# Kernel tuning notes

Measured on AMD Instinct MI355X. Metric: run time of the kernel, lower is better.

## Reference

```python
"""Two layers of a bidirectional hybrid encoder trunk with parallel head groups.

Each layer (sandwich RMSNorm around every sub-layer):
  1. token mixing: one combined input projection feeds three parallel head groups
     (A differential attention, B LongNet-style dilated sliding-window attention,
     C multi-head latent attention). Their outputs are concatenated and passed
     through one output projection.
  2. cross-attention (4 heads) into 256 memory tokens.
  3. dense SwiGLU FFN.
Inputs:  x (BATCH, SEQ, D_MODEL) f32, mem (BATCH, 256, D_MODEL) f32,
         positions (BATCH, SEQ) int32, plus per-layer parameters stacked on a DEPTH axis.
Output:  (BATCH, SEQ, D_MODEL).
"""
import math
import jax, jax.numpy as jnp
from jax import lax
import numpy as np


D_MODEL = 1024
BATCH = 16
SEQ = 2048
DEPTH = 2

HEAD_DIM = 64
ROPE_THETA = 500000.0
ROT_DIM = HEAD_DIM // 4
NORM_EPS = 1e-6
Q_BLOCK = 128
NEG_INF = -1e30
N_NORMS = 7

A_HEADS = 4
A_QK_DIM = 64
A_V_DIM = 2 * A_QK_DIM
B_HEADS = 4
B_PATTERNS = ((128, 1), (512, 4), (2048, 16))
C_HEADS = 4
C_Q_RANK = 256
C_KV_RANK = 128
C_NOPE_DIM = 64
C_ROPE_DIM = 32
C_V_DIM = 64
MEM_LEN = 256
MEM_HEADS = 4
MEM_HEAD_DIM = 64
D_FF = -(-(8 * D_MODEL) // (3 * 256)) * 256

A_WIDTH = A_HEADS * A_V_DIM
B_WIDTH = B_HEADS * HEAD_DIM
C_WIDTH = C_HEADS * C_V_DIM
D_MIX = A_WIDTH + B_WIDTH + C_WIDTH
IN_SPLITS = (A_HEADS * 2 * A_QK_DIM, A_HEADS * 2 * A_QK_DIM, A_WIDTH,
             B_WIDTH, B_WIDTH, B_WIDTH, C_Q_RANK, C_KV_RANK, C_ROPE_DIM)
D_IN = sum(IN_SPLITS)


def rmsnorm(x, g):
    xf = x.astype(jnp.float32)
    y = xf * lax.rsqrt(jnp.mean(xf * xf, axis=-1, keepdims=True) + NORM_EPS)
    return (y * g.astype(jnp.float32)).astype(x.dtype)


def rope_tables(positions, dim):
    inv = ROPE_THETA ** (-jnp.arange(0, dim, 2, dtype=jnp.float32) / dim)
    ang = positions.astype(jnp.float32)[..., None] * inv
    return jnp.cos(ang), jnp.sin(ang)


def apply_rope(x, cos, sin):
    half = cos.shape[-1]
    shape = cos.shape[:2] + (1,) * (x.ndim - 3) + (half,)
    c = cos.reshape(shape).astype(x.dtype)
    s = sin.reshape(shape).astype(x.dtype)
    x1, x2 = x[..., :half], x[..., half:]
    return jnp.concatenate([x1 * c - x2 * s, x2 * c + x1 * s], axis=-1)


def partial_rope(x, cos, sin):
    rd = 2 * cos.shape[-1]
    return jnp.concatenate([apply_rope(x[..., :rd], cos, sin), x[..., rd:]], axis=-1)


def diff_attention(q, k, v, lam, subln_g, lam_init):
    B, S, H = q.shape[:3]
    nb = S // Q_BLOCK
    kh = k.transpose(0, 2, 3, 1, 4)
    vh = v.transpose(0, 2, 1, 3)
    qb = q.transpose(0, 2, 3, 1, 4).reshape(B, H, 2, nb, Q_BLOCK, A_QK_DIM)
    qb = qb.transpose(3, 0, 1, 2, 4, 5)
    scale = A_QK_DIM ** -0.5

    def block(q_blk):
        s = jnp.einsum('bhmqd,bhmkd->bhmqk', q_blk, kh).astype(jnp.float32) * scale
        p = jax.nn.softmax(s, axis=-1)
        w = p[:, :, 0] - lam * p[:, :, 1]
        return jnp.einsum('bhqk,bhkd->bhqd', w.astype(vh.dtype), vh)

    o = lax.map(block, qb)
    o = o.transpose(1, 0, 3, 2, 4).reshape(B, S, H, A_V_DIM)
    o = rmsnorm(o, subln_g) * (1.0 - lam_init)
    return o.reshape(B, S, H * A_V_DIM)


def dilated_branch(q, k, v, window, dilation):
    B, S, H, E = q.shape
    half = window // (2 * dilation)
    blk = half
    L = S // dilation
    Lp = -(-L // blk) * blk
    nb = Lp // blk

    def sub(t):
        return t.reshape(B, L, dilation, H, E).transpose(0, 2, 3, 1, 4)

    qs, ks, vs = sub(q), sub(k), sub(v)
    qb = jnp.pad(qs, ((0, 0), (0, 0), (0, 0), (0, Lp - L), (0, 0))).reshape(B, dilation, H, nb, blk, E)
    pad_kv = ((0, 0), (0, 0), (0, 0), (blk, Lp - L + blk), (0, 0))

    def band(t):
        tp = jnp.pad(t, pad_kv).reshape(B, dilation, H, nb + 2, blk, E)
        return jnp.concatenate([tp[:, :, :, 0:nb], tp[:, :, :, 1:nb + 1], tp[:, :, :, 2:nb + 2]], axis=4)

    kw, vw = band(ks), band(vs)
    jq = np.arange(nb)[:, None, None] * blk + np.arange(blk)[None, :, None]
    jk = (np.arange(nb)[:, None, None] - 1) * blk + np.arange(3 * blk)[None, None, :]
    valid = (np.abs(jq - jk) <= half) & (jk >= 0) & (jk < L)
    s = jnp.einsum('bdhnqe,bdhnke->bdhnqk', qb, kw).astype(jnp.float32) * (E ** -0.5)
    s = jnp.where(valid, s, NEG_INF)
    m = jnp.max(s, axis=-1, keepdims=True)
    e = jnp.exp(s - m)
    den = jnp.sum(e, axis=-1)
    o = jnp.einsum('bdhnqk,bdhnke->bdhnqe', e, vw.astype(jnp.float32)) / den[..., None]
    lse = m[..., 0] + jnp.log(den)
    o = o.reshape(B, dilation, H, Lp, E)[:, :, :, :L].transpose(0, 3, 1, 2, 4).reshape(B, S, H, E)
    lse = lse.reshape(B, dilation, H, Lp)[:, :, :, :L].transpose(0, 3, 1, 2).reshape(B, S, H)
    return o, lse


def dilated_attention(q, k, v):
    B, S, H, E = q.shape
    outs, lses = [], []
    for window, dilation in B_PATTERNS:
        o, lse = dilated_branch(q, k, v, window, dilation)
        outs.append(o)
        lses.append(lse)
    alpha = jax.nn.softmax(jnp.stack(lses, axis=0), axis=0)
    out = jnp.sum(alpha[..., None] * jnp.stack(outs, axis=0), axis=0)
    return out.astype(q.dtype).reshape(B, S, H * E)


def latent_attention(c_q, c_kv, k_rope, q_norm_g, kv_norm_g, w_q_up, w_kv_up, cos_c, sin_c):
    B, S, _ = c_q.shape
    nb = S // Q_BLOCK
    q = (rmsnorm(c_q, q_norm_g) @ w_q_up).reshape(B, S, C_HEADS, C_NOPE_DIM + C_ROPE_DIM)
    q_nope = q[..., :C_NOPE_DIM]
    q_rope = apply_rope(q[..., C_NOPE_DIM:], cos_c, sin_c)
    kv = (rmsnorm(c_kv, kv_norm_g) @ w_kv_up).reshape(B, S, C_HEADS, C_NOPE_DIM + C_V_DIM)
    kn = kv[..., :C_NOPE_DIM].transpose(0, 2, 1, 3)
    vh = kv[..., C_NOPE_DIM:].transpose(0, 2, 1, 3)
    kr = apply_rope(k_rope, cos_c, sin_c)
    qn = q_nope.transpose(0, 2, 1, 3).reshape(B, C_HEADS, nb, Q_BLOCK, C_NOPE_DIM).transpose(2, 0, 1, 3, 4)
    qr = q_rope.transpose(0, 2, 1, 3).reshape(B, C_HEADS, nb, Q_BLOCK, C_ROPE_DIM).transpose(2, 0, 1, 3, 4)
    scale = (C_NOPE_DIM + C_ROPE_DIM) ** -0.5

    def block(args):
        qn_b, qr_b = args
        s = (jnp.einsum('bhqd,bhkd->bhqk', qn_b, kn)
             + jnp.einsum('bhqr,bkr->bhqk', qr_b, kr)).astype(jnp.float32) * scale
        p = jax.nn.softmax(s, axis=-1)
        return jnp.einsum('bhqk,bhkd->bhqd', p.astype(vh.dtype), vh)

    o = lax.map(block, (qn, qr))
    return o.transpose(1, 0, 3, 2, 4).reshape(B, S, C_HEADS * C_V_DIM)


def memory_attention(h, mem_n, w_q, w_kv, w_o):
    B, S, _ = h.shape
    M = mem_n.shape[1]
    q = (h @ w_q).reshape(B, S, MEM_HEADS, MEM_HEAD_DIM)
    kv = (mem_n @ w_kv).reshape(B, M, 2, MEM_HEADS, MEM_HEAD_DIM)
    k, v = kv[:, :, 0], kv[:, :, 1]
    s = jnp.einsum('bqhd,bkhd->bhqk', q, k).astype(jnp.float32) * (MEM_HEAD_DIM ** -0.5)
    p = jax.nn.softmax(s, axis=-1)
    o = jnp.einsum('bhqk,bkhd->bqhd', p.astype(v.dtype), v).reshape(B, S, MEM_HEADS * MEM_HEAD_DIM)
    return o @ w_o


def setup_inputs(seed: int = 0) -> dict:
    key = jax.random.key(seed)
    ks = jax.random.split(key, 20)
    f32 = jnp.float32

    def nrm(k, shape, fan_in):
        return jax.random.normal(k, shape, f32) * (fan_in ** -0.5)

    def gain(k, shape):
        return 1.0 + 0.05 * jax.random.normal(k, shape, f32)

    x = jax.random.normal(ks[0], (BATCH, SEQ, D_MODEL), f32)
    mem = jax.random.normal(ks[1], (BATCH, MEM_LEN, D_MODEL), f32)
    offsets = jax.random.randint(ks[2], (BATCH, 1), 0, 4096, dtype=jnp.int32)
    positions = (offsets + jnp.arange(SEQ, dtype=jnp.int32)[None, :]).astype(jnp.int32)
    return {
        'x': x,
        'mem': mem,
        'positions': positions,
        'norm_gains': gain(ks[3], (DEPTH, N_NORMS, D_MODEL)),
        'w_in': nrm(ks[4], (DEPTH, D_MODEL, D_IN), D_MODEL),
        'w_out': nrm(ks[5], (DEPTH, D_MIX, D_MODEL), D_MIX),
        'diff_lambda': 0.1 * jax.random.normal(ks[6], (DEPTH, 4, A_QK_DIM), f32),
        'diff_subln': gain(ks[7], (DEPTH, A_V_DIM)),
        'mla_q_norm': gain(ks[8], (DEPTH, C_Q_RANK)),
        'mla_kv_norm': gain(ks[9], (DEPTH, C_KV_RANK)),
        'w_mla_q_up': nrm(ks[10], (DEPTH, C_Q_RANK, C_HEADS * (C_NOPE_DIM + C_ROPE_DIM)), C_Q_RANK),
        'w_mla_kv_up': nrm(ks[11], (DEPTH, C_KV_RANK, C_HEADS * (C_NOPE_DIM + C_V_DIM)), C_KV_RANK),
        'w_mem_q': nrm(ks[12], (DEPTH, D_MODEL, MEM_HEADS * MEM_HEAD_DIM), D_MODEL),
        'w_mem_kv': nrm(ks[13], (DEPTH, D_MODEL, 2 * MEM_HEADS * MEM_HEAD_DIM), D_MODEL),
        'w_mem_o': nrm(ks[14], (DEPTH, MEM_HEADS * MEM_HEAD_DIM, D_MODEL), MEM_HEADS * MEM_HEAD_DIM),
        'w_ffn_gate': nrm(ks[15], (DEPTH, D_MODEL, D_FF), D_MODEL),
        'w_ffn_up': nrm(ks[16], (DEPTH, D_MODEL, D_FF), D_MODEL),
        'w_ffn_down': nrm(ks[17], (DEPTH, D_FF, D_MODEL), D_FF),
    }


def reference(x, mem, positions, norm_gains, w_in, w_out, diff_lambda, diff_subln,
              mla_q_norm, mla_kv_norm, w_mla_q_up, w_mla_kv_up, w_mem_q, w_mem_kv,
              w_mem_o, w_ffn_gate, w_ffn_up, w_ffn_down):
    B, S, _ = x.shape
    cos_p, sin_p = rope_tables(positions, ROT_DIM)
    cos_c, sin_c = rope_tables(positions, C_ROPE_DIM)
    split_points = np.cumsum(IN_SPLITS)[:-1].tolist()
    for l in range(DEPTH):
        g = norm_gains[l]
        h = rmsnorm(x, g[0])
        qa, ka, va, qb, kb, vb, cq, ckv, kr = jnp.split(h @ w_in[l], split_points, axis=-1)
        lam_init = 0.8 - 0.6 * math.exp(-0.3 * l)
        lv = diff_lambda[l].astype(jnp.float32)
        lam = jnp.exp(jnp.sum(lv[0] * lv[1])) - jnp.exp(jnp.sum(lv[2] * lv[3])) + lam_init
        qa = partial_rope(qa.reshape(B, S, A_HEADS, 2, A_QK_DIM), cos_p, sin_p)
        ka = partial_rope(ka.reshape(B, S, A_HEADS, 2, A_QK_DIM), cos_p, sin_p)
        oa = diff_attention(qa, ka, va.reshape(B, S, A_HEADS, A_V_DIM), lam, diff_subln[l], lam_init)
        qb = partial_rope(qb.reshape(B, S, B_HEADS, HEAD_DIM), cos_p, sin_p)
        kb = partial_rope(kb.reshape(B, S, B_HEADS, HEAD_DIM), cos_p, sin_p)
        ob = dilated_attention(qb, kb, vb.reshape(B, S, B_HEADS, HEAD_DIM))
        oc = latent_attention(cq, ckv, kr, mla_q_norm[l], mla_kv_norm[l],
                              w_mla_q_up[l], w_mla_kv_up[l], cos_c, sin_c)
        mixed = jnp.concatenate([oa, ob, oc], axis=-1) @ w_out[l]
        x = x + rmsnorm(mixed, g[1])
        h = rmsnorm(x, g[2])
        mem_n = rmsnorm(mem, g[3])
        x = x + rmsnorm(memory_attention(h, mem_n, w_mem_q[l], w_mem_kv[l], w_mem_o[l]), g[4])
        h = rmsnorm(x, g[5])
        f = (jax.nn.silu(h @ w_ffn_gate[l]) * (h @ w_ffn_up[l])) @ w_ffn_down[l]
        x = x + rmsnorm(f, g[6])
    return x
```

## Files before the change

### kernel.hip

```cpp
#include <hip/hip_runtime.h>
#include <hip/hip_cooperative_groups.h>
#include <cstdio>
#include <cstdint>
namespace cg = cooperative_groups;

#define LAS __attribute__((address_space(3)))
constexpr int NWAVES = 8;
constexpr int LDS_BYTES = 147456;
constexpr int BATCH = 16, SEQ = 2048, DM = 1024, MTOK = BATCH * SEQ, DEPTH = 2;
constexpr int DIN = 2720, QKV_LD = 2816, DFF = 2816, MEML = 256, MEMTOK = BATCH * MEML;
constexpr float NORM_EPS = 1e-6f;
constexpr float LOG2E = 1.4426950408889634f;

#define XB_TMO      128
#define XB_XCNT(j)  (256  + 64 * (j))
#define XB_XSUB(j)  (1280 + 64 * (j))
#define XB_XGEN(j)  (2304 + 64 * (j))
#define XB_TOP      3328
#define XB_TOPGEN   3392
#define XCD_BAR_WORDS 3456
#define XB_SPIN_CAP (1u << 18)
__device__ __forceinline__ unsigned xb_ld(unsigned* p)              { return __hip_atomic_load(p, __ATOMIC_RELAXED, __HIP_MEMORY_SCOPE_AGENT); }
__device__ __forceinline__ unsigned xb_add(unsigned* p, unsigned v) { return __hip_atomic_fetch_add(p, v, __ATOMIC_RELAXED, __HIP_MEMORY_SCOPE_AGENT); }
__device__ __forceinline__ unsigned xb_xcc_id() { return (unsigned)__builtin_amdgcn_s_getreg((3 << 11) | 20) & 0xFu; }
#define XB_SPIN(cond, bar) do { unsigned _sp = 0; while (cond) { __builtin_amdgcn_s_sleep(1); \
    if ((++_sp & 255u) == 0u) { if (xb_ld(&(bar)[XB_TMO])) break; if (_sp > XB_SPIN_CAP) { atomicAdd(&(bar)[XB_TMO], 1u); break; } } } } while (0)
struct XcdBarrier { unsigned* bar; unsigned x; volatile LAS unsigned* st; };
__device__ __forceinline__ XcdBarrier xcd_barrier_post(unsigned* bar, volatile LAS unsigned* st) {
    XcdBarrier b; b.bar = bar; b.x = xb_xcc_id(); b.st = st;
    if (threadIdx.x == 0) (void)xb_add(&bar[XB_XCNT(b.x)], 1u);
    return b;
}
__device__ __forceinline__ void xcd_barrier_complete(unsigned* bar, unsigned x, unsigned& nloc, unsigned& nx) {
    const unsigned G = gridDim.x * gridDim.y * gridDim.z;
    unsigned sum, cnt, mine, sp = 0u;
    for (;;) {
        sum = 0u; cnt = 0u; mine = 0u;
#pragma unroll
        for (unsigned j = 0; j < 16; ++j) { const unsigned c = xb_ld(&bar[XB_XCNT(j)]); sum += c; cnt += (c > 0u) ? 1u : 0u; mine = (j == x) ? c : mine; }
        if (sum == G) break;
        __builtin_amdgcn_s_sleep(1);
        if ((++sp & 255u) == 0u) { if (xb_ld(&bar[XB_TMO])) break; if (sp > XB_SPIN_CAP) { atomicAdd(&bar[XB_TMO], 1u); break; } }
    }
    nloc = mine > 0u ? mine : 1u; nx = cnt > 0u ? cnt : 1u;
}
__device__ __forceinline__ void xcd_barrier(const XcdBarrier& b) {
    asm volatile("s_waitcnt vmcnt(0)" ::: "memory");
    __syncthreads();
    if (threadIdx.x == 0) {
        unsigned* bar = b.bar;
        __builtin_amdgcn_s_waitcnt(0);
        unsigned nloc = b.st[0], nx = b.st[1];
        if (nloc == 0u) { xcd_barrier_complete(bar, b.x, nloc, nx); b.st[0] = nloc; b.st[1] = nx; }
        const unsigned old = xb_add(&bar[XB_XSUB(b.x)], 1u);
        const unsigned gen = old / nloc;
        if (old + 1u == (gen + 1u) * nloc) {
            __builtin_amdgcn_fence(__ATOMIC_RELEASE, "agent");
            asm volatile("s_waitcnt vmcnt(0)" ::: "memory");
            const unsigned og = xb_add(&bar[XB_TOP], 1u);
            const unsigned tg = og / nx;
            if (og + 1u == (tg + 1u) * nx) xb_add(&bar[XB_TOPGEN], 1u);
            else XB_SPIN(xb_ld(&bar[XB_TOPGEN]) == tg, bar);
            __builtin_amdgcn_fence(__ATOMIC_ACQUIRE, "agent");
            xb_add(&bar[XB_XGEN(b.x)], 1u);
            asm volatile("s_waitcnt vmcnt(0)" ::: "memory");
        } else {
            XB_SPIN(xb_ld(&bar[XB_XGEN(b.x)]) == gen, bar);
            __builtin_amdgcn_fence(__ATOMIC_ACQUIRE, "agent");
            asm volatile("s_waitcnt vmcnt(0)" ::: "memory");
        }
    }
    __syncthreads();
}

namespace pg8 {
#define PG8_LAS __attribute__((address_space(3)))
typedef unsigned short bf16_t;
typedef short bf16x8 __attribute__((ext_vector_type(8)));
typedef float f32x4 __attribute__((ext_vector_type(4)));
typedef unsigned u32x4 __attribute__((ext_vector_type(4)));
constexpr int BM = 256, BK = 64, HALF = 128, HTB = HALF * BK * 2  , STAGE_BYTES = 8 * HTB, NXCD = 8, WGM = 8;

__host__ __device__ __forceinline__ int lds_byte(int r, int c) { const int st = (r >> 4) * 2 + (c >> 5), rr = r & 15, cc = c & 31, ob = rr * 64 + cc * 2; return st * 1024 + (ob ^ (((ob >> 9) & 1) << 5)); }
__host__ __device__ __forceinline__ void stage_rc(int b, int& R, int& C) { const int st = b / 1024, sb = b % 1024, swz = sb ^ (((sb >> 9) & 1) << 5); R = (st >> 1) * 16 + swz / 64; C = (st & 1) * 32 + (swz % 64) / 2; }
__host__ __device__ __forceinline__ int perm32(int rho) { const int n = rho >> 4, i = rho & 15; return 8 * (i >> 2) + 4 * n + (i & 3); }

struct Unit { int pm, pn; };
struct Gemm { const bf16_t* A; const bf16_t* Bt; int M, N, K, lda; };

struct StaticOrder {
    int nM, nN, nwg, G, c;
    __host__ __device__ void init(int M, int N, int G_, int c_) { nM = M / BM; nN = N / BM; nwg = nM * nN; G = G_; c = c_; }
    __host__ __device__ bool next(int i, Unit& u) const {
        const long L = (long)i * G + c; if (L >= nwg) return false;
        int wgid = (int)L; { const int q = nwg / NXCD, r = nwg % NXCD, xcd = wgid % NXCD, off = wgid / NXCD; wgid = (xcd < r ? xcd * (q + 1) : r * (q + 1) + (xcd - r) * q) + off; }
        const int nig = WGM * nN, gid = wgid / nig, fm = gid * WGM, gsz = (nM - fm) < WGM ? (nM - fm) : WGM;
        u.pm = fm + ((wgid % nig) % gsz); u.pn = (wgid % nig) / gsz; return true;
    }
    __device__ __forceinline__ void a_ready(const Unit&) const {}
    __device__ __forceinline__ void done(const Unit&) const {}
};

template <class Epi, class Sched, bool ALIGN_EPI = false, bool SP2 = false>
__device__ __forceinline__ void gemm_phase(PG8_LAS unsigned char* lds, const Gemm g, const Sched& S, const Epi& E) {
    int tid_ = threadIdx.x; asm volatile("" : "+v"(tid_));
    const int tid = tid_, wid = __builtin_amdgcn_readfirstlane(tid >> 6), lane = tid & 63, wr = wid >> 2, wc = wid & 3, fr = lane & 15, fq = lane >> 4;
    const int K = g.K, nt = K / BK;
    unsigned voffA[2], voffB[2];
#pragma unroll
    for (int i = 0; i < 2; ++i) { int R, C; stage_rc(tid * 16 + i * 8192, R, C); const int Rb = Epi::PERM ? ((R & ~31) + perm32(R & 31)) : R;
        voffA[i] = (unsigned)(R * g.lda + C) * 2u; voffB[i] = (unsigned)(Rb * K + C) * 2u; }
    const size_t kstep = (size_t)(BK * 2);
    const size_t hstepA = (size_t)HALF * g.lda * 2, hstepB = (size_t)HALF * K * 2;
    const size_t tstepA = 2 * hstepA, tstepB = 2 * hstepB;
    const unsigned ldsw = (unsigned)wid * 1024u;
    const int aoff = lds_byte(wr * 64 + fr, fq * 8), boff = lds_byte(wc * 32 + fr, fq * 8);
#define PG8_SA(b, h) (((b) * 2 + (h)) * HTB)
#define PG8_SB(b, h) ((4 + (b) * 2 + (h)) * HTB)
#define PG8_STAGE(bufoff, gbase, voff) do { _Pragma("unroll") for (int _i = 0; _i < 2; ++_i) \
        __builtin_amdgcn_global_load_lds((const unsigned*)((const char*)(gbase) + (voff)[_i]), (PG8_LAS unsigned*)(lds + (bufoff) + ldsw + _i * 8192), 16, 0, 0); } while (0)
#define PG8_LDA(dst, b, h) do { _Pragma("unroll") for (int m = 0; m < 4; ++m) _Pragma("unroll") for (int k = 0; k < 2; ++k) dst[m][k] = *(const PG8_LAS bf16x8*)(lds + PG8_SA(b, h) + aoff + m * 2048 + k * 1024); } while (0)
#define PG8_LDB(dst, b, h) do { _Pragma("unroll") for (int n = 0; n < 2; ++n) _Pragma("unroll") for (int k = 0; k < 2; ++k) dst[n][k] = *(const PG8_LAS bf16x8*)(lds + PG8_SB(b, h) + boff + n * 2048 + k * 1024); } while (0)
#define PG8_MMA(ai, bj, At, Bt) do { __builtin_amdgcn_s_setprio(1); _Pragma("unroll") for (int m = 0; m < 4; ++m) _Pragma("unroll") for (int n = 0; n < 2; ++n) _Pragma("unroll") for (int k = 0; k < 2; ++k) \
        acc[ai][bj][m][n] = __builtin_amdgcn_mfma_f32_16x16x32_bf16(Bt[n][k], At[m][k], acc[ai][bj][m][n], 0, 0, 0); __builtin_amdgcn_s_setprio(0); } while (0)
#define PG8_WAIT_V(n) asm volatile("s_waitcnt vmcnt(" #n ")" ::: "memory")
#define PG8_WAIT_L(n) asm volatile("s_waitcnt lgkmcnt(" #n ")" ::: "memory")
#define PG8_BAR __builtin_amdgcn_s_barrier()
#define PG8_SCHED __builtin_amdgcn_sched_barrier(0)
    Unit cur, nxt; int ui = 0;
    if (!S.next(0, cur)) return;
    f32x4 acc[2][2][4][2];
#pragma unroll
    for (int a = 0; a < 2; ++a)
#pragma unroll
        for (int b = 0; b < 2; ++b)
#pragma unroll
            for (int m = 0; m < 4; ++m)
#pragma unroll
                for (int n = 0; n < 2; ++n) acc[a][b][m][n] = (f32x4){0.f, 0.f, 0.f, 0.f};
    bf16x8 At[4][2], B0[2][2], B1[2][2];
    const char* cA = (const char*)g.A + (size_t)cur.pm * tstepA; const char* cB = (const char*)g.Bt + (size_t)cur.pn * tstepB;
    S.a_ready(cur);
    if constexpr (SP2) {
        PG8_STAGE(PG8_SB(0, 0), cB, voffB); PG8_STAGE(PG8_SB(0, 1), cB + hstepB, voffB); PG8_STAGE(PG8_SA(0, 0), cA, voffA); PG8_STAGE(PG8_SA(0, 1), cA + hstepA, voffA);
        if (wr == 1) PG8_BAR;
        PG8_WAIT_V(2); PG8_BAR;
        PG8_STAGE(PG8_SB(1, 0), cB + kstep, voffB); PG8_STAGE(PG8_SA(1, 0), cA + kstep, voffA); PG8_STAGE(PG8_SB(1, 1), cB + hstepB + kstep, voffB);
        PG8_WAIT_V(6); PG8_BAR;
    } else {
        PG8_STAGE(PG8_SB(0, 0), cB, voffB); PG8_STAGE(PG8_SA(0, 0), cA, voffA); PG8_STAGE(PG8_SB(0, 1), cB + hstepB, voffB); PG8_STAGE(PG8_SA(0, 1), cA + hstepA, voffA);
        if (wr == 1) PG8_BAR;
        PG8_WAIT_V(4); PG8_BAR;
        PG8_STAGE(PG8_SB(1, 0), cB + kstep, voffB); PG8_STAGE(PG8_SA(1, 0), cA + kstep, voffA); PG8_STAGE(PG8_SB(1, 1), cB + hstepB + kstep, voffB);
        PG8_WAIT_V(6); PG8_BAR;
    }
    for (;;) {
        const bool has_next = S.next(ui + 1, nxt);
        const char* nA = has_next ? (const char*)g.A + (size_t)nxt.pm * tstepA : cA; const char* nB = has_next ? (const char*)g.Bt + (size_t)nxt.pn * tstepB : cB;
        for (int t = 0; t < nt; t += 2) {
            const bool last = (t == nt - 2);
            const char* a1 = cA + (size_t)(t + 1) * kstep;
            const char* a2 = last ? nA : cA + (size_t)(t + 2) * kstep; const char* b2 = last ? nB : cB + (size_t)(t + 2) * kstep;
            const char* a3 = a2 + kstep; const char* b3 = b2 + kstep;
            if (last && has_next) S.a_ready(nxt);
            if constexpr (SP2) {
            PG8_LDB(B0, 0, 0); PG8_LDB(B1, 0, 1); PG8_SCHED; PG8_LDA(At, 0, 0); PG8_STAGE(PG8_SA(1, 1), a1 + hstepA, voffA);
            PG8_WAIT_V(8); PG8_WAIT_L(0); PG8_BAR; PG8_MMA(0, 0, At, B0); PG8_MMA(0, 1, At, B1); PG8_BAR; PG8_SCHED;
            PG8_LDA(At, 0, 1); PG8_STAGE(PG8_SB(0, 0), b2, voffB); PG8_STAGE(PG8_SB(0, 1), b2 + hstepB, voffB); PG8_STAGE(PG8_SA(0, 0), a2, voffA);
            PG8_WAIT_V(8); PG8_WAIT_L(0); PG8_BAR; PG8_MMA(1, 0, At, B0); PG8_MMA(1, 1, At, B1); PG8_BAR; PG8_SCHED;
            PG8_LDB(B0, 1, 0); PG8_LDB(B1, 1, 1); PG8_SCHED; PG8_LDA(At, 1, 0); PG8_STAGE(PG8_SA(0, 1), a2 + hstepA, voffA);
            PG8_WAIT_V(8); PG8_WAIT_L(0); PG8_BAR; PG8_MMA(0, 0, At, B0); PG8_MMA(0, 1, At, B1); PG8_BAR; PG8_SCHED;
            PG8_LDA(At, 1, 1); PG8_STAGE(PG8_SB(1, 0), b3, voffB); PG8_STAGE(PG8_SB(1, 1), b3 + hstepB, voffB); PG8_STAGE(PG8_SA(1, 0), a3, voffA);
            PG8_WAIT_V(8); PG8_WAIT_L(0); PG8_BAR; PG8_MMA(1, 0, At, B0); PG8_MMA(1, 1, At, B1); PG8_BAR; PG8_SCHED;
            } else {
            PG8_LDB(B0, 0, 0); PG8_SCHED; PG8_LDA(At, 0, 0); PG8_STAGE(PG8_SA(1, 1), a1 + hstepA, voffA);
            PG8_WAIT_L(8); PG8_BAR; PG8_WAIT_L(0); PG8_MMA(0, 0, At, B0); PG8_BAR; PG8_SCHED;
            PG8_LDB(B1, 0, 1); PG8_STAGE(PG8_SB(0, 0), b2, voffB);
            PG8_BAR; PG8_WAIT_L(0); PG8_MMA(0, 1, At, B1); PG8_BAR;
            PG8_LDA(At, 0, 1); PG8_STAGE(PG8_SA(0, 0), a2, voffA);
            PG8_BAR; PG8_WAIT_L(0); PG8_MMA(1, 0, At, B0); PG8_BAR; PG8_SCHED;
            PG8_STAGE(PG8_SB(0, 1), b2 + hstepB, voffB);
            PG8_WAIT_V(6); PG8_BAR; PG8_MMA(1, 1, At, B1); PG8_BAR;
            PG8_LDB(B0, 1, 0); PG8_SCHED; PG8_LDA(At, 1, 0); PG8_STAGE(PG8_SA(0, 1), a2 + hstepA, voffA);
            PG8_WAIT_L(8); PG8_BAR; PG8_WAIT_L(0); PG8_MMA(0, 0, At, B0); PG8_BAR; PG8_SCHED;
            PG8_LDB(B1, 1, 1); PG8_STAGE(PG8_SB(1, 0), b3, voffB);
            PG8_BAR; PG8_WAIT_L(0); PG8_MMA(0, 1, At, B1); PG8_BAR;
            PG8_LDA(At, 1, 1); PG8_STAGE(PG8_SA(1, 0), a3, voffA);
            PG8_BAR; PG8_WAIT_L(0); PG8_MMA(1, 0, At, B0); PG8_BAR; PG8_SCHED;
            PG8_STAGE(PG8_SB(1, 1), b3 + hstepB, voffB);
            PG8_WAIT_V(6); PG8_BAR; PG8_MMA(1, 1, At, B1); PG8_BAR;
            }
        }
        if constexpr (ALIGN_EPI) { if (wr == 0) PG8_BAR; }
        if constexpr (!Epi::AFTER_DRAIN) { E(acc, cur, wr, wc, fr, fq); S.done(cur); }
        if (!has_next) break;
#pragma unroll
        for (int a = 0; a < 2; ++a)
#pragma unroll
            for (int b = 0; b < 2; ++b)
#pragma unroll
                for (int m = 0; m < 4; ++m)
#pragma unroll
                    for (int n = 0; n < 2; ++n) acc[a][b][m][n] = (f32x4){0.f, 0.f, 0.f, 0.f};
        cur = nxt; cA = nA; cB = nB; ++ui;
        if constexpr (ALIGN_EPI) { if (wr == 1) PG8_BAR; }
    }
    PG8_WAIT_V(0);
    if constexpr (!ALIGN_EPI) { if (wr == 0) PG8_BAR; }
    PG8_BAR;
    if constexpr (Epi::AFTER_DRAIN) { E.fused(acc, cur, wr, wc, fr, fq, lds, wid, lane); S.done(cur); }
#undef PG8_SA
#undef PG8_SB
#undef PG8_STAGE
#undef PG8_LDA
#undef PG8_LDB
#undef PG8_MMA
#undef PG8_WAIT_V
#undef PG8_WAIT_L
#undef PG8_BAR
#undef PG8_SCHED
}
}

namespace pg8 {
__device__ __forceinline__ unsigned cvt_pk_bf16(float lo, float hi) { unsigned r; asm volatile("v_cvt_pk_bf16_f32 %0, %1, %2" : "=v"(r) : "v"(lo), "v"(hi)); return r; }
__device__ __forceinline__ void store8(bf16_t* p, const f32x4 v0, const f32x4 v1) {
    u32x4 w; w.x = cvt_pk_bf16(v0[0], v0[1]); w.y = cvt_pk_bf16(v0[2], v0[3]); w.z = cvt_pk_bf16(v1[0], v1[1]); w.w = cvt_pk_bf16(v1[2], v1[3]);
    *(u32x4*)p = w;
}
__device__ __forceinline__ void rot4(f32x4& a, f32x4& b, const f32x4 c, const f32x4 s) {
    const f32x4 x1 = a, x2 = b; a = x1 * c - x2 * s; b = x2 * c + x1 * s;
}
struct EpiPlain {
    static constexpr bool PERM = true, AFTER_DRAIN = false;
    bf16_t* O; int ldc;
    __device__ __forceinline__ void operator()(const f32x4 (&acc)[2][2][4][2], const Unit& u, int wr, int wc, int fr, int fq) const {
        const int row0 = u.pm * BM + wr * 64 + fr, col0 = u.pn * BM + wc * 32 + 8 * fq;
#pragma unroll
        for (int ai = 0; ai < 2; ++ai)
#pragma unroll
            for (int m = 0; m < 4; ++m) { bf16_t* rowp = O + (size_t)(row0 + ai * HALF + m * 16) * ldc + col0;
#pragma unroll
                for (int bj = 0; bj < 2; ++bj) store8(rowp + bj * HALF, acc[ai][bj][m][0], acc[ai][bj][m][1]); }
    }
};
struct EpiQKV {
    static constexpr bool PERM = true, AFTER_DRAIN = false;
    bf16_t* O; const float* ropeP; const float* ropeC; float* cqssq; float* ckvssq;
    __device__ __forceinline__ void operator()(const f32x4 (&acc)[2][2][4][2], const Unit& u, int wr, int wc, int fr, int fq) const {
        const int pn = u.pn;
        const int row0 = u.pm * BM + wr * 64 + fr, col0 = pn * BM + wc * 32 + 8 * fq;
        const bool rope64 = ((pn < 4) || pn == 6 || pn == 7) && !(wc & 1) && (fq < 2);
        const bool ropekr = (pn == 10) && (wc == 0);
#pragma unroll
        for (int ai = 0; ai < 2; ++ai)
#pragma unroll
            for (int m = 0; m < 4; ++m) {
                const int row = row0 + ai * HALF + m * 16;
                f32x4 v[2][2];
#pragma unroll
                for (int bj = 0; bj < 2; ++bj) { v[bj][0] = acc[ai][bj][m][0]; v[bj][1] = acc[ai][bj][m][1]; }
                if (rope64) {
                    const f32x4 c = *(const f32x4*)(ropeP + (size_t)row * 16 + fq * 4), s = *(const f32x4*)(ropeP + (size_t)row * 16 + 8 + fq * 4);
                    rot4(v[0][0], v[0][1], c, s); rot4(v[1][0], v[1][1], c, s);
                }
                if (ropekr) {
                    const f32x4 c = *(const f32x4*)(ropeC + (size_t)row * 32 + fq * 4), s = *(const f32x4*)(ropeC + (size_t)row * 32 + 16 + fq * 4);
                    rot4(v[1][0], v[1][1], c, s);
                }
                if (pn == 9 || pn == 10) {
                    float ss = 0.f;
#pragma unroll
                    for (int e = 0; e < 4; ++e) ss += v[0][0][e] * v[0][0][e] + v[0][1][e] * v[0][1][e];
                    if (pn == 9) {
#pragma unroll
                        for (int e = 0; e < 4; ++e) ss += v[1][0][e] * v[1][0][e] + v[1][1][e] * v[1][1][e];
                    }
                    ss += __shfl_xor(ss, 16); ss += __shfl_xor(ss, 32);
                    if (fq == 0) { float* dst = (pn == 9) ? cqssq : ckvssq; dst[(size_t)row * 4 + wc] = ss; }
                }
                bf16_t* rowp = O + (size_t)row * QKV_LD + col0;
                store8(rowp, v[0][0], v[0][1]); store8(rowp + HALF, v[1][0], v[1][1]);
                asm volatile("" ::: "memory");
            }
    }
};
template <bool ROPE, int NCOLS> struct EpiMLA {
    static constexpr bool PERM = true, AFTER_DRAIN = false;
    bf16_t* O; const float* ssq; const float* ropeC;
    __device__ __forceinline__ void operator()(const f32x4 (&acc)[2][2][4][2], const Unit& u, int wr, int wc, int fr, int fq) const {
        const int row0 = u.pm * BM + wr * 64 + fr, col0 = u.pn * BM + wc * 32 + 8 * fq;
#pragma unroll
        for (int ai = 0; ai < 2; ++ai)
#pragma unroll
            for (int m = 0; m < 4; ++m) {
                const int row = row0 + ai * HALF + m * 16;
                const f32x4 p = *(const f32x4*)(ssq + (size_t)row * 4);
                const float rstd = __builtin_amdgcn_rsqf(((p[0] + p[1]) + (p[2] + p[3])) * (1.0f / NCOLS) + NORM_EPS);
#pragma unroll
                for (int bj = 0; bj < 2; ++bj) {
                    const int c0 = col0 + bj * HALF;
                    f32x4 v0 = acc[ai][bj][m][0] * rstd, v1 = acc[ai][bj][m][1] * rstd;
                    if (ROPE) { const int w = c0 % 96;
                        if (c0 < 384 && w >= 64) { const int f = (w - 64) >> 3;
                            const f32x4 c = *(const f32x4*)(ropeC + (size_t)row * 32 + f * 4), s = *(const f32x4*)(ropeC + (size_t)row * 32 + 16 + f * 4);
                            rot4(v0, v1, c, s); } }
                    store8(O + (size_t)row * 512 + c0, v0, v1);
                }
                asm volatile("" ::: "memory");
            }
    }
};
struct EpiSwiGLU {
    static constexpr bool PERM = true, AFTER_DRAIN = false;
    bf16_t* O;
    __device__ __forceinline__ void operator()(const f32x4 (&acc)[2][2][4][2], const Unit& u, int wr, int wc, int fr, int fq) const {
        const int row0 = u.pm * BM + wr * 64 + fr, col0 = u.pn * HALF + wc * 32 + 8 * fq;
#pragma unroll
        for (int ai = 0; ai < 2; ++ai)
#pragma unroll
            for (int m = 0; m < 4; ++m) {
                f32x4 hh[2];
#pragma unroll
                for (int n = 0; n < 2; ++n) { const f32x4 g = acc[ai][0][m][n], uu = acc[ai][1][m][n];
#pragma unroll
                    for (int e = 0; e < 4; ++e) hh[n][e] = g[e] * uu[e] * __builtin_amdgcn_rcpf(1.0f + __builtin_amdgcn_exp2f(-g[e] * LOG2E)); }
                store8(O + (size_t)(row0 + ai * HALF + m * 16) * DFF + col0, hh[0], hh[1]);
            }
    }
};
}

typedef unsigned short bf16_t;
namespace att {
using bf16x8 = __attribute__((ext_vector_type(8))) short;
using s16x4  = __attribute__((ext_vector_type(4))) short;
using f32x16 = __attribute__((ext_vector_type(16))) float;
using u32x4  = __attribute__((ext_vector_type(4))) unsigned;
#define SBAR() __builtin_amdgcn_sched_barrier(0)
__device__ __forceinline__ int crow(int r, int hi) { return (r & 3) + 8 * (r >> 2) + 4 * hi; }
__device__ __forceinline__ unsigned cvtpk(float lo, float hi) { unsigned r; asm volatile("v_cvt_pk_bf16_f32 %0, %1, %2" : "=v"(r) : "v"(lo), "v"(hi)); return r; }
__device__ __forceinline__ unsigned short f2bf(float f) { unsigned u = __builtin_bit_cast(unsigned, f); return (unsigned short)((u + 0x7fffu + ((u >> 16) & 1u)) >> 16); }
__device__ __forceinline__ int ka_off(int row, int c) { return row * 128 + ((c ^ ((row >> 1) & 7)) << 4); }
__device__ __forceinline__ int kb_off(int row, int c) { return row * 64 + ((c ^ ((row >> 2) & 3)) << 4); }
template <int NCB> __device__ __forceinline__ int v_st(int k, int c) { const int kk = (k & ~0xC) | ((k & 4) << 1) | ((k & 8) >> 1); return ((kk >> 3) * NCB + (c >> 5)) * 512 + ((kk & 7) * 32 + (c & 31)) * 2; }
__device__ __forceinline__ int v_rd_base(int lane) { return ((lane & 3) << 3) | (((lane >> 2) & 3) << 6) | (((lane >> 4) & 1) << 5) | (((lane >> 5) & 1) << 8); }
template <int NCB> constexpr int v_rd_off(int d0, int ks, int half) { return d0 * 512 + ks * (2 * NCB * 512) + half * (NCB * 512); }
template <int OFF> __device__ __forceinline__ s16x4 tr_read(unsigned vb) {
    s16x4 r; asm volatile("ds_read_b64_tr_b16 %0, %1 offset:%2" : "=&v"(r) : "v"(vb), "i"(OFF) : "memory"); return r;
}
template <int D0, int NCB> __device__ __forceinline__ void pv_one(f32x16& od, unsigned vb, bf16x8 pa0, bf16x8 pa1, bf16x8 pa2, bf16x8 pa3) {
    const s16x4 l0 = tr_read<v_rd_off<NCB>(D0, 0, 0)>(vb), h0 = tr_read<v_rd_off<NCB>(D0, 0, 1)>(vb), l1 = tr_read<v_rd_off<NCB>(D0, 1, 0)>(vb), h1 = tr_read<v_rd_off<NCB>(D0, 1, 1)>(vb);
    const s16x4 l2 = tr_read<v_rd_off<NCB>(D0, 2, 0)>(vb), h2 = tr_read<v_rd_off<NCB>(D0, 2, 1)>(vb), l3 = tr_read<v_rd_off<NCB>(D0, 3, 0)>(vb), h3 = tr_read<v_rd_off<NCB>(D0, 3, 1)>(vb);
    asm volatile("s_waitcnt lgkmcnt(0)" ::: "memory"); SBAR();
#define ATT_PK(L, H) (bf16x8){L[0], L[1], L[2], L[3], H[0], H[1], H[2], H[3]}
    od = __builtin_amdgcn_mfma_f32_32x32x16_bf16(pa0, ATT_PK(l0, h0), od, 0, 0, 0);
    od = __builtin_amdgcn_mfma_f32_32x32x16_bf16(pa1, ATT_PK(l1, h1), od, 0, 0, 0);
    od = __builtin_amdgcn_mfma_f32_32x32x16_bf16(pa2, ATT_PK(l2, h2), od, 0, 0, 0);
    od = __builtin_amdgcn_mfma_f32_32x32x16_bf16(pa3, ATT_PK(l3, h3), od, 0, 0, 0);
#undef ATT_PK
}
template <int NCB> __device__ __forceinline__ void pv_all(f32x16* o, unsigned vb, bf16x8 pa0, bf16x8 pa1, bf16x8 pa2, bf16x8 pa3) {
    pv_one<0, NCB>(o[0], vb, pa0, pa1, pa2, pa3); pv_one<1, NCB>(o[1], vb, pa0, pa1, pa2, pa3);
    if constexpr (NCB == 4) { pv_one<2, NCB>(o[2], vb, pa0, pa1, pa2, pa3); pv_one<3, NCB>(o[3], vb, pa0, pa1, pa2, pa3); }
}
constexpr float THR = 8.f;
__device__ __forceinline__ float rowmax32(const f32x16& p0, const f32x16& p1) {
    float pmax = p0[0];
#pragma unroll
    for (int r = 1; r < 16; ++r) pmax = fmaxf(pmax, p0[r]);
#pragma unroll
    for (int r = 0; r < 16; ++r) pmax = fmaxf(pmax, p1[r]);
    auto rr = __builtin_amdgcn_permlane32_swap(__float_as_uint(pmax), __float_as_uint(pmax), false, false);
    return fmaxf(__uint_as_float(rr[0]), __uint_as_float(rr[1]));
}
__device__ __forceinline__ void partialSM(f32x16& p0, f32x16& p1, float& m_reg, float& alpha) {
    const float pmax = rowmax32(p0, p1);
    float mn;
    if (__builtin_expect(__all(pmax - m_reg <= THR), 1)) { mn = m_reg; alpha = 1.f; }
    else { mn = fmaxf(m_reg, pmax); alpha = __builtin_amdgcn_exp2f(m_reg - mn); m_reg = mn; }
#pragma unroll
    for (int r = 0; r < 16; ++r) { p0[r] -= mn; p1[r] -= mn; }
#pragma unroll
    for (int r = 0; r < 16; ++r) p0[r] = __builtin_amdgcn_exp2f(p0[r]);
}
#define ATT_PK4(P, BASE, OUT) do { unsigned a0 = cvtpk(P[BASE + 0], P[BASE + 1]), a1 = cvtpk(P[BASE + 2], P[BASE + 3]);   \
    unsigned b0 = cvtpk(P[BASE + 4], P[BASE + 5]), b1 = cvtpk(P[BASE + 6], P[BASE + 7]);                              \
    auto r0 = __builtin_amdgcn_permlane32_swap(a0, b0, false, false); auto r1 = __builtin_amdgcn_permlane32_swap(a1, b1, false, false); \
    u32x4 w = {r0[0], r1[0], r0[1], r1[1]}; OUT = __builtin_bit_cast(bf16x8, w); } while (0)
__device__ __forceinline__ void finishSM(f32x16& p0, f32x16& p1, float alpha, float& l_reg, bf16x8& pa0, bf16x8& pa1, bf16x8& pa2, bf16x8& pa3) {
#pragma unroll
    for (int r = 0; r < 16; ++r) p1[r] = __builtin_amdgcn_exp2f(p1[r]);
    float ps = 0;
#pragma unroll
    for (int r = 0; r < 16; ++r) ps += p0[r];
#pragma unroll
    for (int r = 0; r < 16; ++r) ps += p1[r];
    { auto rr = __builtin_amdgcn_permlane32_swap(__float_as_uint(ps), __float_as_uint(ps), false, false); ps = __uint_as_float(rr[0]) + __uint_as_float(rr[1]); }
    l_reg = l_reg * alpha + ps;
    ATT_PK4(p0, 0, pa0); ATT_PK4(p0, 8, pa1); ATT_PK4(p1, 0, pa2); ATT_PK4(p1, 8, pa3);
}
template <int NA, int NB> __device__ __forceinline__ void qkt(f32x16& p0, f32x16& p1, const LAS unsigned char* KAs, const LAS unsigned char* KBs, const bf16x8* qr, int r32, int hi) {
    p0 = f32x16{}; p1 = f32x16{};
#pragma unroll
    for (int d0 = 0; d0 < NA; ++d0) { const int o = ka_off(r32, d0 * 2 + hi);
        const bf16x8 b0 = *(const LAS bf16x8*)(KAs + o), b1 = *(const LAS bf16x8*)(KAs + o + 4096);
        p0 = __builtin_amdgcn_mfma_f32_32x32x16_bf16(b0, qr[d0], p0, 0, 0, 0);
        p1 = __builtin_amdgcn_mfma_f32_32x32x16_bf16(b1, qr[d0], p1, 0, 0, 0); }
#pragma unroll
    for (int d0 = 0; d0 < NB; ++d0) { const int o = kb_off(r32, d0 * 2 + hi);
        const bf16x8 b0 = *(const LAS bf16x8*)(KBs + o), b1 = *(const LAS bf16x8*)(KBs + o + 2048);
        p0 = __builtin_amdgcn_mfma_f32_32x32x16_bf16(b0, qr[NA + d0], p0, 0, 0, 0);
        p1 = __builtin_amdgcn_mfma_f32_32x32x16_bf16(b1, qr[NA + d0], p1, 0, 0, 0); }
}
template <int DQKA, int DQKB, int DV> struct PassLay {
    static constexpr int VB = 64 * DV * 2, KAB = 64 * DQKA * 2, KBB = 64 * DQKB * 2, BUF = VB + KAB + KBB, WS_OFF = 2 * BUF, TOTAL = 2 * BUF + NWAVES * 256;
};
template <int DQKA, int DQKB, int DV>
__device__ __forceinline__ void attn_pass(const bf16_t* __restrict__ Qrow, const bf16_t* __restrict__ KA, int ldka, const bf16_t* __restrict__ KB, int ldkb,
                                          const bf16_t* __restrict__ V, int ldv, int NT, LAS unsigned char* lds, f32x16 (&o)[DV / 32], float& l_out) {
    constexpr int NA = DQKA / 16, NB = DQKB / 16, NCB = DV / 32, NVC = DV / 64;
    using L = PassLay<DQKA, DQKB, DV>;
    int tid_ = threadIdx.x; asm volatile("" : "+v"(tid_));
    const int tid = tid_, wid = tid >> 6, lane = tid & 63, r32 = lane & 31, hi = lane >> 5;
    LAS float* al_l = (LAS float*)(lds + L::WS_OFF) + wid * 64 + 32;
    float m_reg = -1e30f, l_reg = 0.f;
#pragma unroll
    for (int d = 0; d < DV / 32; ++d) o[d] = f32x16{};
    bf16x8 qr[NA + NB];
#pragma unroll
    for (int d0 = 0; d0 < NA + NB; ++d0) qr[d0] = *(const bf16x8*)(Qrow + d0 * 16 + hi * 8);
    const int vr0 = (NVC == 2) ? (tid >> 4) : (tid >> 3), vc = (NVC == 2) ? ((tid & 15) * 8) : ((tid & 7) * 8);
    const int vst0 = v_st<NCB>(vr0, vc), vst1 = v_st<NCB>(32 + vr0, vc);
    const int kar = tid >> 3, kac = tid & 7, kast = ka_off(kar, kac);
    const int kbr = (tid >> 2) & 63, kbc = tid & 3, kbst = kb_off(kbr, kbc);
    const bool kbon = (NB > 0) && (tid < 256);
    const unsigned vb0 = (unsigned)(uintptr_t)lds + (unsigned)v_rd_base(lane);
    struct Slot { bf16x8 v0, v1, ka, kb; } sS;
#define ATT_SLOAD(s, k0) do { (s).v0 = *(const bf16x8*)(V + (size_t)((k0) + vr0) * ldv + vc); \
        if (NVC == 2) (s).v1 = *(const bf16x8*)(V + (size_t)((k0) + 32 + vr0) * ldv + vc); \
        (s).ka = *(const bf16x8*)(KA + (size_t)((k0) + kar) * ldka + kac * 8); \
        if (kbon) (s).kb = *(const bf16x8*)(KB + (size_t)((k0) + kbr) * ldkb + kbc * 8); } while (0)
#define ATT_SWRITE(b, s) do { *(LAS bf16x8*)(lds + (b) * L::BUF + vst0) = (s).v0; \
        if (NVC == 2) *(LAS bf16x8*)(lds + (b) * L::BUF + vst1) = (s).v1; \
        *(LAS bf16x8*)(lds + (b) * L::BUF + L::VB + kast) = (s).ka; \
        if (kbon) *(LAS bf16x8*)(lds + (b) * L::BUF + L::VB + L::KAB + kbst) = (s).kb; } while (0)
#define ATT_RESC(a) do { if (__any((a) < 1.f)) { if (hi == 0) al_l[r32] = (a); asm volatile("s_waitcnt lgkmcnt(0)" ::: "memory"); \
        _Pragma("unroll") for (int d = 0; d < DV / 32; ++d) _Pragma("unroll") for (int r = 0; r < 16; ++r) o[d][r] *= al_l[crow(r, hi)]; } } while (0)
#define ATT_K0A (lds + L::VB)
#define ATT_K0B (lds + L::VB + L::KAB)
#define ATT_K1A (lds + L::BUF + L::VB)
#define ATT_K1B (lds + L::BUF + L::VB + L::KAB)
    f32x16 pA0, pA1, pB0, pB1; float alA, alB; bf16x8 pa0, pa1, pa2, pa3;
    __syncthreads();
    ATT_SLOAD(sS, 0); ATT_SWRITE(0, sS); __syncthreads();
    qkt<NA, NB>(pA0, pA1, ATT_K0A, ATT_K0B, qr, r32, hi); partialSM(pA0, pA1, m_reg, alA);
    ATT_SLOAD(sS, 64);
    ATT_SWRITE(1, sS); __syncthreads();
    for (int j = 1; j + 1 < NT; j += 2) {
        SBAR(); qkt<NA, NB>(pB0, pB1, ATT_K1A, ATT_K1B, qr, r32, hi);
        finishSM(pA0, pA1, alA, l_reg, pa0, pa1, pa2, pa3); SBAR();
        ATT_SLOAD(sS, (j + 1) * 64); SBAR();
        pv_all<NCB>(o, vb0, pa0, pa1, pa2, pa3); partialSM(pB0, pB1, m_reg, alB);
        __syncthreads(); ATT_SWRITE(0, sS);
        ATT_RESC(alB); __syncthreads();
        SBAR(); qkt<NA, NB>(pA0, pA1, ATT_K0A, ATT_K0B, qr, r32, hi);
        finishSM(pB0, pB1, alB, l_reg, pa0, pa1, pa2, pa3); SBAR();
        ATT_SLOAD(sS, (j + 2) * 64); SBAR();
        pv_all<NCB>(o, vb0 + L::BUF, pa0, pa1, pa2, pa3); partialSM(pA0, pA1, m_reg, alA);
        __syncthreads(); ATT_SWRITE(1, sS);
        ATT_RESC(alA); __syncthreads();
    }
    SBAR(); qkt<NA, NB>(pB0, pB1, ATT_K1A, ATT_K1B, qr, r32, hi);
    finishSM(pA0, pA1, alA, l_reg, pa0, pa1, pa2, pa3); SBAR();
    pv_all<NCB>(o, vb0, pa0, pa1, pa2, pa3); partialSM(pB0, pB1, m_reg, alB);
    ATT_RESC(alB);
    finishSM(pB0, pB1, alB, l_reg, pa0, pa1, pa2, pa3); SBAR();
    pv_all<NCB>(o, vb0 + L::BUF, pa0, pa1, pa2, pa3);
    l_out = l_reg;
#undef ATT_SLOAD
#undef ATT_SWRITE
#undef ATT_RESC
#undef ATT_K0A
#undef ATT_K0B
#undef ATT_K1A
#undef ATT_K1B
}
__device__ __forceinline__ void row_recip(float l_reg, LAS float* ws, int r32, int hi, float (&rli)[16]) {
    if (hi == 0) ws[r32] = l_reg;
    asm volatile("s_waitcnt lgkmcnt(0)" ::: "memory");
#pragma unroll
    for (int r = 0; r < 16; ++r) rli[r] = __builtin_amdgcn_rcpf(ws[crow(r, hi)]);
}
}

constexpr size_t MiB = 1u << 20;
constexpr size_t WS_CTL = 0, CTL_ZERO_BYTES = 1 * MiB;
constexpr size_t WS_MISC = 1 * MiB;
constexpr size_t WS_ROPEP = 2 * MiB;
constexpr size_t WS_ROPEC = 4 * MiB;
constexpr size_t WS_CQSSQ = 8 * MiB, WS_CKVSSQ = 8 * MiB + 512 * 1024;
constexpr size_t WS_W = 10 * MiB, W_LAYER = 28 * MiB;
constexpr size_t W_IN = 0, W_OUT = 5632 * 1024, W_MQ = 7680 * 1024, W_MKV = 8 * MiB, W_MO = 9 * MiB, W_GU = 9728 * 1024, W_DN = 20992 * 1024, W_QUP = 26 * MiB, W_KVUP = 26 * MiB + 256 * 1024;
constexpr size_t WS_MEMN = 66 * MiB;
constexpr size_t WS_MKV = 74 * MiB;
constexpr size_t WS_XN = 82 * MiB;
constexpr size_t WS_MIX = 146 * MiB;
constexpr size_t WS_R2 = 210 * MiB;
constexpr size_t WS_R1 = 274 * MiB;
constexpr size_t WS_STASH = 450 * MiB;
constexpr size_t WS_END = 482 * MiB;
static_assert(W_OUT == (size_t)2816 * 1024 * 2 && W_GU + (size_t)5632 * 1024 * 2 == W_DN && W_DN + (size_t)1024 * 2816 * 2 <= W_QUP && W_KVUP + 512 * 128 * 2 <= W_LAYER, "weight map");

struct Args { const void* in[18]; float* out; unsigned char* ws; int ph_lo, ph_hi; };
struct Frame {
    LAS unsigned char* lds;
    int tid, lane, wave, vcu, G;
    const __attribute__((address_space(4))) Args* a;
#define FIN(name, i, T) __device__ __forceinline__ const T* name() const { return (const T*)a->in[i]; }
    FIN(x, 0, float) FIN(mem, 1, float) FIN(pos, 2, int) FIN(gains, 3, float) FIN(w_in, 4, float) FIN(w_out, 5, float) FIN(dlam, 6, float) FIN(subln, 7, float)
    FIN(qnorm, 8, float) FIN(kvnorm, 9, float) FIN(w_qup, 10, float) FIN(w_kvup, 11, float) FIN(w_mq, 12, float) FIN(w_mkv, 13, float) FIN(w_mo, 14, float)
    FIN(w_gate, 15, float) FIN(w_up, 16, float) FIN(w_down, 17, float)
#undef FIN
    __device__ __forceinline__ float* out() const { return a->out; }
    __device__ __forceinline__ unsigned char* ws() const { return a->ws; }
#define FWS(name, off, T) __device__ __forceinline__ T* name() const { return (T*)(a->ws + (off)); }
    FWS(misc, WS_MISC, float) FWS(ropeP, WS_ROPEP, float) FWS(ropeC, WS_ROPEC, float) FWS(cqssq, WS_CQSSQ, float) FWS(ckvssq, WS_CKVSSQ, float) FWS(stash, WS_STASH, float)
    FWS(XN, WS_XN, bf16_t) FWS(MEMN, WS_MEMN, bf16_t) FWS(MKV, WS_MKV, bf16_t) FWS(MIX, WS_MIX, bf16_t) FWS(QC, WS_R2, bf16_t) FWS(KVC, WS_R2 + 32 * MiB, bf16_t) FWS(BR, WS_R2, bf16_t)
    FWS(QKV, WS_R1, bf16_t) FWS(H, WS_R1, bf16_t) FWS(MQ, WS_R1, bf16_t) FWS(MO, WS_R1 + 16 * MiB, bf16_t)
#undef FWS
};
__device__ __forceinline__ bf16_t* wptr(const Frame& F, int l, size_t off) { return (bf16_t*)(F.ws() + WS_W + (size_t)l * W_LAYER + off); }
__device__ __forceinline__ float wave_sum(float v) {
#pragma unroll
    for (int o = 1; o < 64; o <<= 1) v += __shfl_xor(v, o);
    return v;
}
__device__ __forceinline__ float bf2f(unsigned short u) { return __uint_as_float((unsigned)u << 16); }
typedef float f32x4_t __attribute__((ext_vector_type(4)));
typedef unsigned u32x2_t __attribute__((ext_vector_type(2)));

__device__ __forceinline__ void unit_A(const Frame& F, int l, int b, int h, int qb) {
    using namespace att;
    const int wid = F.wave, lane = F.lane, r32 = lane & 31, hi = lane >> 5;
    const int row0 = b * SEQ + qb * 256 + wid * 32;
    const bf16_t* kbase = F.QKV() + (size_t)(b * SEQ) * QKV_LD;
    float* stash = F.stash() + ((size_t)(blockIdx.x * NWAVES + wid) * 64) * 64 + lane;
    LAS float* ws = (LAS float*)(F.lds + PassLay<64, 0, 128>::WS_OFF) + wid * 64;
    f32x16 o[4]; float lsum; float rli[16];
#pragma unroll 1
    for (int map = 0; map < 2; ++map) {
        attn_pass<64, 0, 128>(F.QKV() + (size_t)(row0 + r32) * QKV_LD + h * 128 + map * 64, kbase + 512 + h * 128 + map * 64, QKV_LD, nullptr, 0,
                              kbase + 1024 + h * 128, QKV_LD, SEQ / 64, F.lds, o, lsum);
        row_recip(lsum, ws, r32, hi, rli);
        if (map == 0) {
#pragma unroll
            for (int d = 0; d < 4; ++d) { float* sp = stash + d * 1024; asm volatile("" : "+v"(sp));
#pragma unroll
                for (int r = 0; r < 16; ++r) sp[r * 64] = o[d][r] * rli[r]; }
        } else {
            const float lam = F.misc()[l], oml = F.misc()[2 + l];
#pragma unroll
            for (int d = 0; d < 4; ++d) { const float* sp = stash + d * 1024; asm volatile("" : "+v"(sp));
#pragma unroll
                for (int r = 0; r < 16; ++r) o[d][r] = sp[r * 64] - lam * (o[d][r] * rli[r]); }
            float gn[4];
#pragma unroll
            for (int d = 0; d < 4; ++d) gn[d] = F.subln()[l * 128 + d * 32 + r32] * oml;
            bf16_t* mixb = F.MIX() + (size_t)(row0 + 4 * hi) * DM + h * 128 + r32;
#pragma unroll
            for (int r = 0; r < 16; ++r) {
                float s = (o[0][r] * o[0][r] + o[1][r] * o[1][r]) + (o[2][r] * o[2][r] + o[3][r] * o[3][r]);
                s += __shfl_xor(s, 1); s += __shfl_xor(s, 2); s += __shfl_xor(s, 4); s += __shfl_xor(s, 8); s += __shfl_xor(s, 16);
                const float rstd = 1.0f / sqrtf(s * (1.0f / 128.0f) + NORM_EPS);
                bf16_t* dst = mixb + (size_t)((r & 3) + 8 * (r >> 2)) * DM; asm volatile("" : "+v"(dst));
#pragma unroll
                for (int d = 0; d < 4; ++d) dst[d * 32] = f2bf(o[d][r] * rstd * gn[d]);
            }
        }
    }
}
__device__ __forceinline__ void unit_C(const Frame& F, int b, int h, int qb) {
    using namespace att;
    const int wid = F.wave, lane = F.lane, r32 = lane & 31, hi = lane >> 5;
    const int row0 = b * SEQ + qb * 256 + wid * 32;
    LAS float* ws = (LAS float*)(F.lds + PassLay<64, 32, 64>::WS_OFF) + wid * 64;
    f32x16 o[2]; float lsum; float rli[16];
    const bf16_t* kvb = F.KVC() + (size_t)(b * SEQ) * 512 + h * 128;
    attn_pass<64, 32, 64>(F.QC() + (size_t)(row0 + r32) * 512 + h * 96, kvb, 512, F.QKV() + (size_t)(b * SEQ) * QKV_LD + 2688, QKV_LD, kvb + 64, 512, SEQ / 64, F.lds, o, lsum);
    row_recip(lsum, ws, r32, hi, rli);
    bf16_t* outb = F.MIX() + (size_t)(row0 + 4 * hi) * DM + 768 + h * 64 + r32;
#pragma unroll
    for (int r = 0; r < 16; ++r) { bf16_t* dst = outb + (size_t)((r & 3) + 8 * (r >> 2)) * DM; asm volatile("" : "+v"(dst));
#pragma unroll
        for (int d = 0; d < 2; ++d) dst[d * 32] = f2bf(o[d][r] * rli[r]); }
}
__device__ __forceinline__ void unit_M(const Frame& F, int l, int b, int h, int qb) {
    using namespace att;
    const int wid = F.wave, lane = F.lane, r32 = lane & 31, hi = lane >> 5;
    const int row0 = b * SEQ + qb * 256 + wid * 32;
    LAS float* ws = (LAS float*)(F.lds + PassLay<64, 0, 64>::WS_OFF) + wid * 64;
    f32x16 o[2]; float lsum; float rli[16];
    const bf16_t* kvb = F.MKV() + (size_t)l * MEMTOK * 512 + (size_t)(b * MEML) * 512 + h * 64;
    attn_pass<64, 0, 64>(F.MQ() + (size_t)(row0 + r32) * 256 + h * 64, kvb, 512, nullptr, 0, kvb + 256, 512, MEML / 64, F.lds, o, lsum);
    row_recip(lsum, ws, r32, hi, rli);
    bf16_t* outb = F.MO() + (size_t)(row0 + 4 * hi) * 256 + h * 64 + r32;
#pragma unroll
    for (int r = 0; r < 16; ++r) { bf16_t* dst = outb + (size_t)((r & 3) + 8 * (r >> 2)) * 256; asm volatile("" : "+v"(dst));
#pragma unroll
        for (int d = 0; d < 2; ++d) dst[d * 32] = f2bf(o[d][r] * rli[r]); }
}
__device__ __forceinline__ void dil_unit(const Frame& F, int b, int h, int r4, int a) {
    using namespace att;
    const int wid = F.wave, lane = F.lane, r32 = lane & 31, hi = lane >> 5;
    LAS unsigned char* vl = F.lds + wid * 8192;
    LAS float* ws = (LAS float*)(F.lds + 65536) + wid * 64;
    const unsigned vb = (unsigned)(uintptr_t)vl + (unsigned)v_rd_base(lane);
    const bf16_t* base = F.QKV() + (size_t)(b * SEQ) * QKV_LD;
    const int pq = 128 * a + 4 * r32 + r4;
    bf16x8 qr[4];
#pragma unroll
    for (int d0 = 0; d0 < 4; ++d0) qr[d0] = *(const bf16x8*)(base + (size_t)pq * QKV_LD + 1536 + h * 64 + d0 * 16 + hi * 8);
    float m_reg = -1e30f, l_reg = 0.f; f32x16 o[2]; o[0] = f32x16{}; o[1] = f32x16{};
#pragma unroll 1
    for (int ti = 0; ti < 19; ++ti) {
        int kb0, stride, lim, cls;
        if (ti < 3) { const int t = (ti == 0) ? 1 : (ti == 1 ? 0 : 2); kb0 = 128 * a - 256 + 256 * t + r4; stride = 4; lim = 256; cls = -1; }
        else if (ti < 7) { const int t = ti - 3; kb0 = 128 * a - 64 + 64 * t; stride = 1; lim = 64; cls = -1; }
        else { const int c = (ti - 7) / 3, t = (ti - 7) % 3; kb0 = 128 * a - 1024 + 1024 * t + 4 * c + r4; stride = 16; lim = 1024; cls = c; }
        if (kb0 + 63 * stride < 0 || kb0 >= SEQ) continue;
        f32x16 p0 = f32x16{}, p1 = f32x16{};
        {
            int k0p = kb0 + stride * r32, k1p = kb0 + stride * (32 + r32);
            k0p = k0p < 0 ? 0 : (k0p > SEQ - 1 ? SEQ - 1 : k0p); k1p = k1p < 0 ? 0 : (k1p > SEQ - 1 ? SEQ - 1 : k1p);
            const bf16_t* kp0 = base + (size_t)k0p * QKV_LD + 1792 + h * 64 + hi * 8;
            const bf16_t* kp1 = base + (size_t)k1p * QKV_LD + 1792 + h * 64 + hi * 8;
#pragma unroll
            for (int d0 = 0; d0 < 4; ++d0) { const bf16x8 b0 = *(const bf16x8*)(kp0 + d0 * 16), b1 = *(const bf16x8*)(kp1 + d0 * 16);
                p0 = __builtin_amdgcn_mfma_f32_32x32x16_bf16(b0, qr[d0], p0, 0, 0, 0);
                p1 = __builtin_amdgcn_mfma_f32_32x32x16_bf16(b1, qr[d0], p1, 0, 0, 0); }
        }
        bf16x8 vreg[8];
#pragma unroll
        for (int i = 0; i < 8; ++i) { int kp = kb0 + stride * (8 * i + (lane >> 3)); kp = kp < 0 ? 0 : (kp > SEQ - 1 ? SEQ - 1 : kp);
            vreg[i] = *(const bf16x8*)(base + (size_t)kp * QKV_LD + 2048 + h * 64 + (lane & 7) * 8); }
        const bool clsok = (cls < 0) || ((r32 & 3) == cls);
#pragma unroll
        for (int r = 0; r < 16; ++r) {
            const int kpa = kb0 + stride * crow(r, hi), kpb = kpa + 32 * stride;
            const int da = kpa - pq, db = kpb - pq;
            const bool va = clsok && kpa >= 0 && kpa < SEQ && da <= lim && da >= -lim;
            const bool vbb = clsok && kpb >= 0 && kpb < SEQ && db <= lim && db >= -lim;
            p0[r] = va ? p0[r] : -1e30f; p1[r] = vbb ? p1[r] : -1e30f;
        }
        const float pmax = rowmax32(p0, p1);
        const float mn = fmaxf(m_reg, pmax), alpha = __builtin_amdgcn_exp2f(m_reg - mn);
        m_reg = mn;
        float ps = 0.f;
#pragma unroll
        for (int r = 0; r < 16; ++r) { p0[r] = __builtin_amdgcn_exp2f(p0[r] - mn); p1[r] = __builtin_amdgcn_exp2f(p1[r] - mn); ps += p0[r] + p1[r]; }
        { auto rr = __builtin_amdgcn_permlane32_swap(__float_as_uint(ps), __float_as_uint(ps), false, false); ps = __uint_as_float(rr[0]) + __uint_as_float(rr[1]); }
        l_reg = l_reg * alpha + ps;
        if (hi == 0) ws[32 + r32] = alpha;
        bf16x8 pa0, pa1, pa2, pa3;
        ATT_PK4(p0, 0, pa0); ATT_PK4(p0, 8, pa1); ATT_PK4(p1, 0, pa2); ATT_PK4(p1, 8, pa3);
#pragma unroll
        for (int i = 0; i < 8; ++i) *(LAS bf16x8*)(vl + v_st<2>(8 * i + (lane >> 3), (lane & 7) * 8)) = vreg[i];
        asm volatile("s_waitcnt lgkmcnt(0)" ::: "memory");
#pragma unroll
        for (int d = 0; d < 2; ++d)
#pragma unroll
            for (int r = 0; r < 16; ++r) o[d][r] *= ws[32 + crow(r, hi)];
        pv_all<2>(o, vb, pa0, pa1, pa2, pa3);
    }
    float rli[16];
    row_recip(l_reg, ws, r32, hi, rli);
    bf16_t* outb = F.MIX() + (size_t)(b * SEQ + 128 * a + 16 * hi + r4) * DM + 512 + h * 64 + r32;
#pragma unroll
    for (int r = 0; r < 16; ++r) { bf16_t* dst = outb + (size_t)(4 * ((r & 3) + 8 * (r >> 2))) * DM; asm volatile("" : "+v"(dst));
#pragma unroll
        for (int d = 0; d < 2; ++d) dst[d * 32] = f2bf(o[d][r] * rli[r]); }
}

__device__ __forceinline__ void row_pass(const Frame& F, const float* xin, float* xout, const bf16_t* br, const float* g, bf16_t* xn) {
    const int gw = blockIdx.x * NWAVES + F.wave, NGW = F.G * NWAVES, lane = F.lane;
    f32x4_t gv[4];
#pragma unroll
    for (int j = 0; j < 4; ++j) gv[j] = *(const f32x4_t*)(g + 256 * j + 4 * lane);
    for (int m = gw; m < MTOK; m += NGW) {
        f32x4_t bv[4], xv[4]; float s = 0.f;
#pragma unroll
        for (int j = 0; j < 4; ++j) { const u32x2_t w = *(const u32x2_t*)(br + (size_t)m * DM + 256 * j + 4 * lane);
            bv[j][0] = __uint_as_float(w.x << 16); bv[j][1] = __uint_as_float(w.x & 0xffff0000u); bv[j][2] = __uint_as_float(w.y << 16); bv[j][3] = __uint_as_float(w.y & 0xffff0000u);
            xv[j] = *(const f32x4_t*)(xin + (size_t)m * DM + 256 * j + 4 * lane);
            s += (bv[j][0] * bv[j][0] + bv[j][1] * bv[j][1]) + (bv[j][2] * bv[j][2] + bv[j][3] * bv[j][3]); }
        const float rb = 1.0f / sqrtf(wave_sum(s) * (1.0f / DM) + NORM_EPS);
        float s2 = 0.f;
#pragma unroll
        for (int j = 0; j < 4; ++j) { xv[j] = xv[j] + bv[j] * rb * gv[j];
            *(f32x4_t*)(xout + (size_t)m * DM + 256 * j + 4 * lane) = xv[j];
            s2 += (xv[j][0] * xv[j][0] + xv[j][1] * xv[j][1]) + (xv[j][2] * xv[j][2] + xv[j][3] * xv[j][3]); }
        if (xn) {
            const float rx = 1.0f / sqrtf(wave_sum(s2) * (1.0f / DM) + NORM_EPS);
#pragma unroll
            for (int j = 0; j < 4; ++j) { u32x2_t w; w.x = pg8::cvt_pk_bf16(xv[j][0] * rx, xv[j][1] * rx); w.y = pg8::cvt_pk_bf16(xv[j][2] * rx, xv[j][3] * rx);
                *(u32x2_t*)(xn + (size_t)m * DM + 256 * j + 4 * lane) = w; }
        }
    }
}
__device__ __forceinline__ void norm_row(const float* src, bf16_t* dst, int lane) {
    f32x4_t v[4]; float s = 0.f;
#pragma unroll
    for (int j = 0; j < 4; ++j) { v[j] = *(const f32x4_t*)(src + 256 * j + 4 * lane); s += (v[j][0] * v[j][0] + v[j][1] * v[j][1]) + (v[j][2] * v[j][2] + v[j][3] * v[j][3]); }
    const float r = 1.0f / sqrtf(wave_sum(s) * (1.0f / DM) + NORM_EPS);
#pragma unroll
    for (int j = 0; j < 4; ++j) { u32x2_t w; w.x = pg8::cvt_pk_bf16(v[j][0] * r, v[j][1] * r); w.y = pg8::cvt_pk_bf16(v[j][2] * r, v[j][3] * r);
        *(u32x2_t*)(dst + 256 * j + 4 * lane) = w; }
}

__constant__ float ROPE_INV[24] = {1.000000000e+00f, 1.939227447e-01f, 3.760603093e-02f, 7.292664737e-03f, 1.414213562e-03f, 2.742481757e-04f, 5.318295897e-05f, 1.031338538e-05f, 1.000000000e+00f, 4.403666027e-01f, 1.939227447e-01f, 8.539710029e-02f, 3.760603093e-02f, 1.656044008e-02f, 7.292664737e-03f, 3.211445995e-03f, 1.414213562e-03f, 6.227724219e-04f, 2.742481757e-04f, 1.207697374e-04f, 5.318295897e-05f, 2.341999896e-05f, 1.031338538e-05f, 4.541670481e-06f};
__device__ __forceinline__ int orig16(int p) { return (p & 3) | ((p & 4) << 1) | ((p & 8) >> 1); }
__device__ __forceinline__ int origkr(int p) { return (p & 3) + 4 * (p >> 3) + 16 * ((p >> 2) & 1); }
constexpr int N_WKINDS = 9;
__device__ __forceinline__ int witems(int kind) {
    return kind == 0 ? 16 * 88 : kind == 1 ? 16 * 32 : kind == 2 ? 16 * 8 : kind == 3 ? 16 * 16 : kind == 4 ? 4 * 32 : kind == 5 ? 16 * 176 : kind == 6 ? 44 * 32 : kind == 7 ? 4 * 16 : 2 * 16;
}
__device__ __forceinline__ void wmap(int kind, int n, int& src, float& scale, bool& second) {
    src = n; scale = 1.f; second = false;
    if (kind == 0) {
        if (n >= DIN) { src = -1; return; }
        const bool qsec = (n < 512) || (n >= 1536 && n < 1792);
        const bool ropesec = (n < 1024) || (n >= 1536 && n < 2048);
        if (qsec) scale = 0.125f * LOG2E;
        if (ropesec && (n & 63) < 16) src = (n & ~15) | orig16(n & 15);
        if (n >= 2688) src = 2688 + origkr(n - 2688);
    } else if (kind == 2) { scale = 0.125f * LOG2E; }
    else if (kind == 5) { const int t = n >> 8, bj = (n >> 7) & 1, j = n & 127; src = t * 128 + j; second = (bj != 0); }
    else if (kind == 7) {
        if (n >= 384) { src = -1; return; }
        const int h = n / 96, w = n - 96 * h; src = 96 * h + (w < 64 ? w : 64 + origkr(w - 64)); scale = 0.10206207261596575f * LOG2E;
    }
}
__device__ __forceinline__ void prep_item(const Frame& F, int l, int kind, int item, LAS float* scr, int lane) {
    const float* g = F.gains() + (size_t)l * 7 * DM;
    const float* W; const float* W2 = nullptr; const float* gain = nullptr; bf16_t* dst; int K, Nsrc, Ndst;
    if (kind == 0)      { W = F.w_in() + (size_t)l * DM * DIN; gain = g; dst = wptr(F, l, W_IN); K = DM; Nsrc = DIN; Ndst = QKV_LD; }
    else if (kind == 1) { W = F.w_out() + (size_t)l * DM * DM; dst = wptr(F, l, W_OUT); K = DM; Nsrc = DM; Ndst = DM; }
    else if (kind == 2) { W = F.w_mq() + (size_t)l * DM * 256; gain = g + 2 * DM; dst = wptr(F, l, W_MQ); K = DM; Nsrc = 256; Ndst = 256; }
    else if (kind == 3) { W = F.w_mkv() + (size_t)l * DM * 512; gain = g + 3 * DM; dst = wptr(F, l, W_MKV); K = DM; Nsrc = 512; Ndst = 512; }
    else if (kind == 4) { W = F.w_mo() + (size_t)l * 256 * DM; dst = wptr(F, l, W_MO); K = 256; Nsrc = DM; Ndst = DM; }
    else if (kind == 5) { W = F.w_gate() + (size_t)l * DM * DFF; W2 = F.w_up() + (size_t)l * DM * DFF; gain = g + 5 * DM; dst = wptr(F, l, W_GU); K = DM; Nsrc = DFF; Ndst = 2 * DFF; }
    else if (kind == 6) { W = F.w_down() + (size_t)l * DFF * DM; dst = wptr(F, l, W_DN); K = DFF; Nsrc = DM; Ndst = DM; }
    else if (kind == 7) { W = F.w_qup() + (size_t)l * 256 * 384; gain = F.qnorm() + l * 256; dst = wptr(F, l, W_QUP); K = 256; Nsrc = 384; Ndst = 512; }
    else                { W = F.w_kvup() + (size_t)l * 128 * 512; gain = F.kvnorm() + l * 128; dst = wptr(F, l, W_KVUP); K = 128; Nsrc = 512; Ndst = 512; }
    const int nblk = Ndst / 32, kb = item / nblk, nb = item % nblk, k0 = 64 * kb, n0 = 32 * nb;
    int src; float scale; bool second; wmap(kind, n0 + (lane & 31), src, scale, second);
    if (second) W = W2;
#pragma unroll 8
    for (int i = 0; i < 32; ++i) { const int kk = 2 * i + (lane >> 5); float v = 0.f;
        if (src >= 0) { v = W[(size_t)(k0 + kk) * Nsrc + src] * scale; if (gain) v *= gain[k0 + kk]; }
        scr[kk * 33 + (lane & 31)] = v; }
    asm volatile("s_waitcnt lgkmcnt(0)" ::: "memory");
    const int c = lane & 7;
#pragma unroll
    for (int j = 0; j < 4; ++j) { const int n = (lane >> 3) + 8 * j; const LAS float* s = scr + (8 * c) * 33 + n;
        pg8::u32x4 o4; o4.x = pg8::cvt_pk_bf16(s[0 * 33], s[1 * 33]); o4.y = pg8::cvt_pk_bf16(s[2 * 33], s[3 * 33]); o4.z = pg8::cvt_pk_bf16(s[4 * 33], s[5 * 33]); o4.w = pg8::cvt_pk_bf16(s[6 * 33], s[7 * 33]);
        *(pg8::u32x4*)(dst + (size_t)(n0 + n) * K + k0 + 8 * c) = o4; }
    asm volatile("s_waitcnt lgkmcnt(0)" ::: "memory");
}
__device__ __forceinline__ void prologue(const Frame& F) {
    LAS float* scr = (LAS float*)(F.lds + F.wave * 16384);
    const int gw = blockIdx.x * NWAVES + F.wave, NGW = F.G * NWAVES;
    int per_layer = 0;
#pragma unroll
    for (int k = 0; k < N_WKINDS; ++k) per_layer += witems(k);
    for (int it = gw; it < 2 * per_layer; it += NGW) {
        const int l = it / per_layer; int r = it - l * per_layer, kind = 0;
        while (r >= witems(kind)) { r -= witems(kind); ++kind; }
        prep_item(F, l, kind, r, scr, F.lane);
    }
    for (int m = gw; m < MTOK; m += NGW) norm_row(F.x() + (size_t)m * DM, F.XN() + (size_t)m * DM, F.lane);
    for (int m = gw; m < MEMTOK; m += NGW) norm_row(F.mem() + (size_t)m * DM, F.MEMN() + (size_t)m * DM, F.lane);
    const int gt = blockIdx.x * (NWAVES * 64) + F.tid, NGT = F.G * NWAVES * 64;
    for (int i = gt; i < MTOK * 24; i += NGT) {
        const int row = i / 24, f = i - row * 24;
        const float p = (float)F.pos()[row];
        const float inv = ROPE_INV[f];
        const float ang = p * inv;
        const double t = (double)ang * 0.15915494309189535; const float fr = (float)(t - rint(t));
        const float cs = __builtin_amdgcn_cosf(fr), sn = __builtin_amdgcn_sinf(fr);
        if (f < 8) { F.ropeP()[(size_t)row * 16 + f] = cs; F.ropeP()[(size_t)row * 16 + 8 + f] = sn; }
        else { const int ff = f - 8; F.ropeC()[(size_t)row * 32 + ff] = cs; F.ropeC()[(size_t)row * 32 + 16 + ff] = sn; }
    }
    if (blockIdx.x == 0 && F.tid < 2) {
        const int l = F.tid; const float* lv = F.dlam() + l * 4 * 64; float s01 = 0.f, s23 = 0.f;
        for (int i = 0; i < 64; ++i) { s01 += lv[i] * lv[64 + i]; s23 += lv[128 + i] * lv[192 + i]; }
        const float lam_init = 0.8f - 0.6f * expf(-0.3f * (float)l);
        F.misc()[l] = expf(s01) - expf(s23) + lam_init; F.misc()[2 + l] = 1.0f - lam_init;
    }
}

constexpr int N_PHASES = 3 + 12 * DEPTH;
constexpr int ATT_LDS_MAX = att::PassLay<64, 0, 128>::TOTAL;
static_assert(ATT_LDS_MAX <= 131072 && att::PassLay<64, 32, 64>::TOTAL <= 131072, "attention LDS");

__global__ void __launch_bounds__(NWAVES * 64, 2) mk_fwd(Args args) {
    extern __shared__ __attribute__((aligned(16))) unsigned char lds_raw[];
    cg::grid_group grid = cg::this_grid();
    Frame F;
    F.lds = (LAS unsigned char*)lds_raw;
    F.tid = threadIdx.x; F.lane = F.tid & 63; F.wave = __builtin_amdgcn_readfirstlane(F.tid >> 6);
    F.G = gridDim.x; { const int bx = blockIdx.x; F.vcu = (F.G % 8 == 0) ? (bx % 8) * (F.G / 8) + bx / 8 : bx; }
    const __attribute__((address_space(4))) Args* ap = (const __attribute__((address_space(4))) Args*)__builtin_amdgcn_kernarg_segment_ptr();
    F.a = ap;
    unsigned char* ws = F.ws();

    volatile LAS unsigned* misc_lds = (volatile LAS unsigned*)(F.lds + 131072);
    for (int u = F.tid; u < 64; u += NWAVES * 64) misc_lds[u] = 0u;
    __syncthreads();
    XcdBarrier bar = xcd_barrier_post((unsigned*)(ws + WS_CTL) + 4096, misc_lds + 8);

    for (int ph = args.ph_lo; ph < args.ph_hi; ++ph) {
        { int t_ = threadIdx.x; asm volatile("" : "+v"(t_)); F.tid = t_; F.lane = t_ & 63; F.wave = __builtin_amdgcn_readfirstlane(t_ >> 6); const __attribute__((address_space(4))) Args* a_ = ap; asm volatile("" : "+s"(a_)); F.a = a_; }
        int l = 0, k = -1;
        if (ph == 0) k = -1; else if (ph <= 2) { k = -2; l = ph - 1; } else { l = (ph - 3) / 12; k = (ph - 3) % 12; }
        if (k == -1) {
#ifndef NO_PRO
            prologue(F);
#endif
        } else if (k == -2 || k == 3 || k == 5 || k == 7 || k == 10) {
            pg8::Gemm g; pg8::EpiPlain E; int c = (int)blockIdx.x;
            if (k == -2) { g = pg8::Gemm{F.MEMN(), wptr(F, l, W_MKV), MEMTOK, 512, DM, DM}; E = pg8::EpiPlain{F.MKV() + (size_t)l * MEMTOK * 512, 512}; c = (c + 128 * l) % F.G; }
            else if (k == 3) { g = pg8::Gemm{F.MIX(), wptr(F, l, W_OUT), MTOK, DM, DM, DM}; E = pg8::EpiPlain{F.BR(), DM}; }
            else if (k == 5) { g = pg8::Gemm{F.XN(), wptr(F, l, W_MQ), MTOK, 256, DM, DM}; E = pg8::EpiPlain{F.MQ(), 256}; }
            else if (k == 7) { g = pg8::Gemm{F.MO(), wptr(F, l, W_MO), MTOK, DM, 256, 256}; E = pg8::EpiPlain{F.BR(), DM}; }
            else { g = pg8::Gemm{F.H(), wptr(F, l, W_DN), MTOK, DM, DFF, DFF}; E = pg8::EpiPlain{F.BR(), DM}; }
            pg8::StaticOrder S; S.init(g.M, g.N, F.G, c);
#ifndef NO_PLAIN
            pg8::gemm_phase<pg8::EpiPlain, pg8::StaticOrder, true, true>(F.lds, g, S, E);
#endif
        } else if (k == 0) {
            pg8::Gemm g{F.XN(), wptr(F, l, W_IN), MTOK, QKV_LD, DM, DM}; pg8::StaticOrder S; S.init(MTOK, QKV_LD, F.G, (int)blockIdx.x);
            pg8::EpiQKV E{F.QKV(), F.ropeP(), F.ropeC(), F.cqssq(), F.ckvssq()};
#ifndef NO_QKV
            pg8::gemm_phase<pg8::EpiQKV, pg8::StaticOrder, true, true>(F.lds, g, S, E);
#endif
        } else if (k == 1) {
            int kq = 256, kkv = 128; asm volatile("" : "+s"(kq), "+s"(kkv));
            { pg8::Gemm g{F.QKV() + 2304, wptr(F, l, W_QUP), MTOK, 512, kq, QKV_LD}; pg8::StaticOrder S; S.init(MTOK, 512, F.G, (int)blockIdx.x);
              pg8::EpiMLA<true, 256> E{F.QC(), F.cqssq(), F.ropeC()};
#ifndef NO_MLA
              pg8::gemm_phase<pg8::EpiMLA<true, 256>, pg8::StaticOrder, true, true>(F.lds, g, S, E);
#endif
 }
            { pg8::Gemm g{F.QKV() + 2560, wptr(F, l, W_KVUP), MTOK, 512, kkv, QKV_LD}; pg8::StaticOrder S; S.init(MTOK, 512, F.G, (int)blockIdx.x);
              pg8::EpiMLA<false, 128> E{F.KVC(), F.ckvssq(), F.ropeC()};
#ifndef NO_MLA
              pg8::gemm_phase<pg8::EpiMLA<false, 128>, pg8::StaticOrder, true, true>(F.lds, g, S, E);
#endif
 }
        } else if (k == 2) {
#ifndef NO_A
#pragma unroll 1
            for (int i = 0; i < 2; ++i) { const int u = 2 * F.vcu + i; unit_A(F, l, u >> 5, (u >> 3) & 3, u & 7); }
#endif
#ifndef NO_C
#pragma unroll 1
            for (int i = 0; i < 2; ++i) { const int u = 2 * F.vcu + i; unit_C(F, u >> 5, (u >> 3) & 3, u & 7); }
#endif
            __syncthreads();
#ifndef NO_B
#pragma unroll 1
            for (int i = 0; i < 2; ++i) { const int w = (F.vcu * NWAVES + F.wave) + 2048 * i; dil_unit(F, w >> 8, (w >> 6) & 3, (w >> 4) & 3, w & 15); }
#endif
        } else if (k == 4 || k == 8 || k == 11) {
            const float* g = F.gains() + (size_t)l * 7 * DM + (k == 4 ? 1 : (k == 8 ? 4 : 6)) * DM;
#ifndef NO_ROW
            row_pass(F, (k == 4 && l == 0) ? F.x() : F.out(), F.out(), F.BR(), g, (k == 11 && l == DEPTH - 1) ? nullptr : F.XN());
#endif
        } else if (k == 6) {
#ifndef NO_M
#pragma unroll 1
            for (int i = 0; i < 2; ++i) { const int u = 2 * F.vcu + i; unit_M(F, l, u >> 5, (u >> 3) & 3, u & 7); }
#endif
        } else if (k == 9) {
            pg8::Gemm g{F.XN(), wptr(F, l, W_GU), MTOK, 2 * DFF, DM, DM}; pg8::StaticOrder S; S.init(MTOK, 2 * DFF, F.G, (int)blockIdx.x);
            pg8::EpiSwiGLU E{F.H()};
#ifndef NO_GU
            pg8::gemm_phase<pg8::EpiSwiGLU, pg8::StaticOrder, true, true>(F.lds, g, S, E);
#endif
        }
        if (ph + 1 < args.ph_hi && !(ph == 1 || ph == 2)) {
            if (ph == 0) { __threadfence(); grid.sync(); } else xcd_barrier(bar);
        }
    }
}

extern "C" void kernel_launch(void* const* d_in, const int* in_sizes, int n_in, void* d_out, int out_size, void* d_ws, size_t ws_size, hipStream_t stream) {
    static int grid = 0;
    if (grid == 0) {
        int dev = 0, cus = 0, per_cu = 0;
        if (n_in != 18 || in_sizes[0] != MTOK * DM || out_size != MTOK * DM || ws_size < WS_END) {
            fprintf(stderr, "kernel_launch: unexpected shapes / workspace (n_in %d, ws %zu < %zu?)\n", n_in, ws_size, (size_t)WS_END); grid = -1; return; }
        (void)hipGetDevice(&dev);
        (void)hipDeviceGetAttribute(&cus, hipDeviceAttributeMultiprocessorCount, dev);
        (void)hipFuncSetAttribute((const void*)mk_fwd, hipFuncAttributeMaxDynamicSharedMemorySize, LDS_BYTES);
        (void)hipOccupancyMaxActiveBlocksPerMultiprocessor(&per_cu, (const void*)mk_fwd, NWAVES * 64, LDS_BYTES);
        (void)hipGetLastError();
        grid = cus;
        if (per_cu < 1) fprintf(stderr, "kernel_launch: occupancy query says %d blocks per CU\n", per_cu);
    }
    if (grid < 0) return;
    (void)hipMemsetAsync((char*)d_ws + WS_CTL, 0, CTL_ZERO_BYTES, stream);
    Args a{};
    for (int i = 0; i < 18; ++i) a.in[i] = d_in[i];
    a.out = (float*)d_out; a.ws = (unsigned char*)d_ws;
#ifdef MK_SPLIT
    for (int ph = 0; ph < N_PHASES; ++ph) {
        if (ph == 1 || ph == 2) continue;
        a.ph_lo = (ph == 3) ? 1 : ph; a.ph_hi = ph + 1;
        void* kargs[] = {&a};
        hipError_t e = hipLaunchCooperativeKernel((const void*)mk_fwd, dim3(grid), dim3(NWAVES * 64), kargs, LDS_BYTES, stream);
        if (e != hipSuccess) { fprintf(stderr, "cooperative launch failed: %s (grid %d)\n", hipGetErrorString(e), grid); break; }
    }
#else
    a.ph_lo = 0; a.ph_hi = N_PHASES;
    void* kargs[] = {&a};
    hipError_t e = hipLaunchCooperativeKernel((const void*)mk_fwd, dim3(grid), dim3(NWAVES * 64), kargs, LDS_BYTES, stream);
    if (e != hipSuccess) fprintf(stderr, "cooperative launch failed: %s (grid %d)\n", hipGetErrorString(e), grid);
#endif
}
```

Baseline: 3.600 ms.

## Keep residual stream in bf16, defer RMSNorm scale to GEMM epilogues, prefetch K/V tiles

The f32 residual stream is replaced by a bf16 copy, and the normalized activation buffer is dropped. Row_pass now writes un-normalized bf16 x plus a per-row rstd, and the QKV, memory-Q and SwiGLU epilogues apply that scale. The dilated attention loop now double-buffers its K fragments one tile ahead, and the differential-attention K/V staging load is issued earlier. A probe mechanism (PROBE_MASK/PROBE_SUB) is also added to rerun phases for timing. Holding the residual stream in bf16 adds rounding error that accumulates across layers.

New measurement: 3.460 ms. -3.9%, faster.

```diff
diff --git a/kernel.hip b/kernel.hip
--- a/kernel.hip
+++ b/kernel.hip
@@ -233,20 +233,22 @@
 }
 struct EpiPlain {
     static constexpr bool PERM = true, AFTER_DRAIN = false;
-    bf16_t* O; int ldc;
+    bf16_t* O; int ldc; const float* rs;
     __device__ __forceinline__ void operator()(const f32x4 (&acc)[2][2][4][2], const Unit& u, int wr, int wc, int fr, int fq) const {
         const int row0 = u.pm * BM + wr * 64 + fr, col0 = u.pn * BM + wc * 32 + 8 * fq;
 #pragma unroll
         for (int ai = 0; ai < 2; ++ai)
 #pragma unroll
-            for (int m = 0; m < 4; ++m) { bf16_t* rowp = O + (size_t)(row0 + ai * HALF + m * 16) * ldc + col0;
-#pragma unroll
-                for (int bj = 0; bj < 2; ++bj) store8(rowp + bj * HALF, acc[ai][bj][m][0], acc[ai][bj][m][1]); }
+            for (int m = 0; m < 4; ++m) { const int row = row0 + ai * HALF + m * 16; bf16_t* rowp = O + (size_t)row * ldc + col0;
+                const float sc = rs ? rs[row] : 1.0f;
+#pragma unroll
+                for (int bj = 0; bj < 2; ++bj) store8(rowp + bj * HALF, acc[ai][bj][m][0] * sc, acc[ai][bj][m][1] * sc);
+                asm volatile("" ::: "memory"); }
     }
 };
 struct EpiQKV {
     static constexpr bool PERM = true, AFTER_DRAIN = false;
-    bf16_t* O; const float* ropeP; const float* ropeC; float* cqssq; float* ckvssq;
+    bf16_t* O; const float* ropeP; const float* ropeC; float* cqssq; float* ckvssq; const float* rs;
     __device__ __forceinline__ void operator()(const f32x4 (&acc)[2][2][4][2], const Unit& u, int wr, int wc, int fr, int fq) const {
         const int pn = u.pn;
         const int row0 = u.pm * BM + wr * 64 + fr, col0 = pn * BM + wc * 32 + 8 * fq;
@@ -259,7 +261,7 @@
                 const int row = row0 + ai * HALF + m * 16;
                 f32x4 v[2][2];
 #pragma unroll
-                for (int bj = 0; bj < 2; ++bj) { v[bj][0] = acc[ai][bj][m][0]; v[bj][1] = acc[ai][bj][m][1]; }
+                for (int bj = 0; bj < 2; ++bj) { v[bj][0] = acc[ai][bj][m][0] * rs[row]; v[bj][1] = acc[ai][bj][m][1] * rs[row]; }
                 if (rope64) {
                     const f32x4 c = *(const f32x4*)(ropeP + (size_t)row * 16 + fq * 4), s = *(const f32x4*)(ropeP + (size_t)row * 16 + 8 + fq * 4);
                     rot4(v[0][0], v[0][1], c, s); rot4(v[1][0], v[1][1], c, s);
@@ -313,19 +315,20 @@
 };
 struct EpiSwiGLU {
     static constexpr bool PERM = true, AFTER_DRAIN = false;
-    bf16_t* O;
+    bf16_t* O; const float* rs;
     __device__ __forceinline__ void operator()(const f32x4 (&acc)[2][2][4][2], const Unit& u, int wr, int wc, int fr, int fq) const {
         const int row0 = u.pm * BM + wr * 64 + fr, col0 = u.pn * HALF + wc * 32 + 8 * fq;
 #pragma unroll
         for (int ai = 0; ai < 2; ++ai)
 #pragma unroll
             for (int m = 0; m < 4; ++m) {
-                f32x4 hh[2];
-#pragma unroll
-                for (int n = 0; n < 2; ++n) { const f32x4 g = acc[ai][0][m][n], uu = acc[ai][1][m][n];
+                f32x4 hh[2]; const float sc = rs[row0 + ai * HALF + m * 16];
+#pragma unroll
+                for (int n = 0; n < 2; ++n) { const f32x4 g = acc[ai][0][m][n] * sc, uu = acc[ai][1][m][n] * sc;
 #pragma unroll
                     for (int e = 0; e < 4; ++e) hh[n][e] = g[e] * uu[e] * __builtin_amdgcn_rcpf(1.0f + __builtin_amdgcn_exp2f(-g[e] * LOG2E)); }
                 store8(O + (size_t)(row0 + ai * HALF + m * 16) * DFF + col0, hh[0], hh[1]);
+                asm volatile("" ::: "memory");
             }
     }
 };
@@ -453,22 +456,20 @@
 #define ATT_K1B (lds + L::BUF + L::VB + L::KAB)
     f32x16 pA0, pA1, pB0, pB1; float alA, alB; bf16x8 pa0, pa1, pa2, pa3;
     __syncthreads();
-    ATT_SLOAD(sS, 0); ATT_SWRITE(0, sS); __syncthreads();
+    ATT_SLOAD(sS, 0); ATT_SWRITE(0, sS); ATT_SLOAD(sS, 64); __syncthreads();
     qkt<NA, NB>(pA0, pA1, ATT_K0A, ATT_K0B, qr, r32, hi); partialSM(pA0, pA1, m_reg, alA);
-    ATT_SLOAD(sS, 64);
-    ATT_SWRITE(1, sS); __syncthreads();
+    ATT_SWRITE(1, sS); if (2 < NT) ATT_SLOAD(sS, 128);
+    __syncthreads();
     for (int j = 1; j + 1 < NT; j += 2) {
         SBAR(); qkt<NA, NB>(pB0, pB1, ATT_K1A, ATT_K1B, qr, r32, hi);
         finishSM(pA0, pA1, alA, l_reg, pa0, pa1, pa2, pa3); SBAR();
-        ATT_SLOAD(sS, (j + 1) * 64); SBAR();
         pv_all<NCB>(o, vb0, pa0, pa1, pa2, pa3); partialSM(pB0, pB1, m_reg, alB);
-        __syncthreads(); ATT_SWRITE(0, sS);
+        __syncthreads(); ATT_SWRITE(0, sS); ATT_SLOAD(sS, (j + 2) * 64);
         ATT_RESC(alB); __syncthreads();
         SBAR(); qkt<NA, NB>(pA0, pA1, ATT_K0A, ATT_K0B, qr, r32, hi);
         finishSM(pB0, pB1, alB, l_reg, pa0, pa1, pa2, pa3); SBAR();
-        ATT_SLOAD(sS, (j + 2) * 64); SBAR();
         pv_all<NCB>(o, vb0 + L::BUF, pa0, pa1, pa2, pa3); partialSM(pA0, pA1, m_reg, alA);
-        __syncthreads(); ATT_SWRITE(1, sS);
+        __syncthreads(); ATT_SWRITE(1, sS); if (j + 3 < NT) ATT_SLOAD(sS, (j + 3) * 64);
         ATT_RESC(alA); __syncthreads();
     }
     SBAR(); qkt<NA, NB>(pB0, pB1, ATT_K1A, ATT_K1B, qr, r32, hi);
@@ -504,7 +505,8 @@
 constexpr size_t W_IN = 0, W_OUT = 5632 * 1024, W_MQ = 7680 * 1024, W_MKV = 8 * MiB, W_MO = 9 * MiB, W_GU = 9728 * 1024, W_DN = 20992 * 1024, W_QUP = 26 * MiB, W_KVUP = 26 * MiB + 256 * 1024;
 constexpr size_t WS_MEMN = 66 * MiB;
 constexpr size_t WS_MKV = 74 * MiB;
-constexpr size_t WS_XN = 82 * MiB;
+constexpr size_t WS_XB = 82 * MiB;
+constexpr size_t WS_RS = 9 * MiB;
 constexpr size_t WS_MIX = 146 * MiB;
 constexpr size_t WS_R2 = 210 * MiB;
 constexpr size_t WS_R1 = 274 * MiB;
@@ -526,7 +528,7 @@
     __device__ __forceinline__ unsigned char* ws() const { return a->ws; }
 #define FWS(name, off, T) __device__ __forceinline__ T* name() const { return (T*)(a->ws + (off)); }
     FWS(misc, WS_MISC, float) FWS(ropeP, WS_ROPEP, float) FWS(ropeC, WS_ROPEC, float) FWS(cqssq, WS_CQSSQ, float) FWS(ckvssq, WS_CKVSSQ, float) FWS(stash, WS_STASH, float)
-    FWS(XN, WS_XN, bf16_t) FWS(MEMN, WS_MEMN, bf16_t) FWS(MKV, WS_MKV, bf16_t) FWS(MIX, WS_MIX, bf16_t) FWS(QC, WS_R2, bf16_t) FWS(KVC, WS_R2 + 32 * MiB, bf16_t) FWS(BR, WS_R2, bf16_t)
+    FWS(XB, WS_XB, bf16_t) FWS(RS, WS_RS, float) FWS(MEMN, WS_MEMN, bf16_t) FWS(MKV, WS_MKV, bf16_t) FWS(MIX, WS_MIX, bf16_t) FWS(QC, WS_R2, bf16_t) FWS(KVC, WS_R2 + 32 * MiB, bf16_t) FWS(BR, WS_R2, bf16_t)
     FWS(QKV, WS_R1, bf16_t) FWS(H, WS_R1, bf16_t) FWS(MQ, WS_R1, bf16_t) FWS(MO, WS_R1 + 16 * MiB, bf16_t)
 #undef FWS
 };
@@ -610,6 +612,39 @@
 #pragma unroll
         for (int d = 0; d < 2; ++d) dst[d * 32] = f2bf(o[d][r] * rli[r]); }
 }
+__device__ __forceinline__ void dil_tile(int ti, int a, int r4, int& kb0, int& stride, int& lim, int& cls) {
+    if (ti < 3) { const int t = (ti == 0) ? 1 : (ti == 1 ? 0 : 2); kb0 = 128 * a - 256 + 256 * t + r4; stride = 4; lim = 256; cls = -1; }
+    else if (ti < 7) { const int t = ti - 3; kb0 = 128 * a - 64 + 64 * t; stride = 1; lim = 64; cls = -1; }
+    else { const int c = (ti - 7) / 3, t = (ti - 7) % 3; kb0 = 128 * a - 1024 + 1024 * t + 4 * c + r4; stride = 16; lim = 1024; cls = c; }
+}
+__device__ __forceinline__ int clampi(int v, int lo, int hi) { return v < lo ? lo : (v > hi ? hi : v); }
+#define DIL_LOADK(KF, ti_) do { int kb0_, st_, lim_, cls_; dil_tile((ti_) < 19 ? (ti_) : 18, a, r4, kb0_, st_, lim_, cls_); \
+        const bf16_t* kp0_ = base + (size_t)clampi(kb0_ + st_ * r32, 0, SEQ - 1) * QKV_LD + 1792 + h * 64 + hi * 8; \
+        const bf16_t* kp1_ = base + (size_t)clampi(kb0_ + st_ * (32 + r32), 0, SEQ - 1) * QKV_LD + 1792 + h * 64 + hi * 8; \
+        _Pragma("unroll") for (int d0 = 0; d0 < 4; ++d0) { KF[d0] = *(const bf16x8*)(kp0_ + d0 * 16); KF[4 + d0] = *(const bf16x8*)(kp1_ + d0 * 16); } } while (0)
+#define DIL_STEP(KF, KN, ti_) do { int kb0, stride, lim, cls; dil_tile((ti_), a, r4, kb0, stride, lim, cls); \
+        DIL_LOADK(KN, (ti_) + 1); \
+        if (!(kb0 + 63 * stride < 0 || kb0 >= SEQ)) { \
+        bf16x8 VF[8]; \
+        _Pragma("unroll") for (int i = 0; i < 8; ++i) VF[i] = *(const bf16x8*)(base + (size_t)clampi(kb0 + stride * (8 * i + (lane >> 3)), 0, SEQ - 1) * QKV_LD + 2048 + h * 64 + (lane & 7) * 8); \
+        f32x16 p0 = f32x16{}, p1 = f32x16{}; \
+        _Pragma("unroll") for (int d0 = 0; d0 < 4; ++d0) { p0 = __builtin_amdgcn_mfma_f32_32x32x16_bf16(KF[d0], qr[d0], p0, 0, 0, 0); p1 = __builtin_amdgcn_mfma_f32_32x32x16_bf16(KF[4 + d0], qr[d0], p1, 0, 0, 0); } \
+        const bool clsok = (cls < 0) || ((r32 & 3) == cls); \
+        _Pragma("unroll") for (int r = 0; r < 16; ++r) { \
+            const int kpa = kb0 + stride * crow(r, hi), kpb = kpa + 32 * stride; const int da = kpa - pq, db = kpb - pq; \
+            const bool va = clsok && kpa >= 0 && kpa < SEQ && da <= lim && da >= -lim; const bool vbb = clsok && kpb >= 0 && kpb < SEQ && db <= lim && db >= -lim; \
+            p0[r] = va ? p0[r] : -1e30f; p1[r] = vbb ? p1[r] : -1e30f; } \
+        const float pmax = rowmax32(p0, p1); const float mn = fmaxf(m_reg, pmax), alpha = __builtin_amdgcn_exp2f(m_reg - mn); m_reg = mn; \
+        float ps = 0.f; \
+        _Pragma("unroll") for (int r = 0; r < 16; ++r) { p0[r] = __builtin_amdgcn_exp2f(p0[r] - mn); p1[r] = __builtin_amdgcn_exp2f(p1[r] - mn); ps += p0[r] + p1[r]; } \
+        { auto rr = __builtin_amdgcn_permlane32_swap(__float_as_uint(ps), __float_as_uint(ps), false, false); ps = __uint_as_float(rr[0]) + __uint_as_float(rr[1]); } \
+        l_reg = l_reg * alpha + ps; \
+        if (hi == 0) ws[32 + r32] = alpha; \
+        bf16x8 pa0, pa1, pa2, pa3; ATT_PK4(p0, 0, pa0); ATT_PK4(p0, 8, pa1); ATT_PK4(p1, 0, pa2); ATT_PK4(p1, 8, pa3); \
+        _Pragma("unroll") for (int i = 0; i < 8; ++i) *(LAS bf16x8*)(vl + v_st<2>(8 * i + (lane >> 3), (lane & 7) * 8)) = VF[i]; \
+        asm volatile("s_waitcnt lgkmcnt(0)" ::: "memory"); \
+        _Pragma("unroll") for (int d = 0; d < 2; ++d) _Pragma("unroll") for (int r = 0; r < 16; ++r) o[d][r] *= ws[32 + crow(r, hi)]; \
+        pv_all<2>(o, vb, pa0, pa1, pa2, pa3); } } while (0)
 __device__ __forceinline__ void dil_unit(const Frame& F, int b, int h, int r4, int a) {
     using namespace att;
     const int wid = F.wave, lane = F.lane, r32 = lane & 31, hi = lane >> 5;
@@ -622,56 +657,12 @@
 #pragma unroll
     for (int d0 = 0; d0 < 4; ++d0) qr[d0] = *(const bf16x8*)(base + (size_t)pq * QKV_LD + 1536 + h * 64 + d0 * 16 + hi * 8);
     float m_reg = -1e30f, l_reg = 0.f; f32x16 o[2]; o[0] = f32x16{}; o[1] = f32x16{};
+    bf16x8 kA[8], kB[8];
+    DIL_LOADK(kA, 0);
 #pragma unroll 1
-    for (int ti = 0; ti < 19; ++ti) {
-        int kb0, stride, lim, cls;
-        if (ti < 3) { const int t = (ti == 0) ? 1 : (ti == 1 ? 0 : 2); kb0 = 128 * a - 256 + 256 * t + r4; stride = 4; lim = 256; cls = -1; }
-        else if (ti < 7) { const int t = ti - 3; kb0 = 128 * a - 64 + 64 * t; stride = 1; lim = 64; cls = -1; }
-        else { const int c = (ti - 7) / 3, t = (ti - 7) % 3; kb0 = 128 * a - 1024 + 1024 * t + 4 * c + r4; stride = 16; lim = 1024; cls = c; }
-        if (kb0 + 63 * stride < 0 || kb0 >= SEQ) continue;
-        f32x16 p0 = f32x16{}, p1 = f32x16{};
-        {
-            int k0p = kb0 + stride * r32, k1p = kb0 + stride * (32 + r32);
-            k0p = k0p < 0 ? 0 : (k0p > SEQ - 1 ? SEQ - 1 : k0p); k1p = k1p < 0 ? 0 : (k1p > SEQ - 1 ? SEQ - 1 : k1p);
-            const bf16_t* kp0 = base + (size_t)k0p * QKV_LD + 1792 + h * 64 + hi * 8;
-            const bf16_t* kp1 = base + (size_t)k1p * QKV_LD + 1792 + h * 64 + hi * 8;
-#pragma unroll
-            for (int d0 = 0; d0 < 4; ++d0) { const bf16x8 b0 = *(const bf16x8*)(kp0 + d0 * 16), b1 = *(const bf16x8*)(kp1 + d0 * 16);
-                p0 = __builtin_amdgcn_mfma_f32_32x32x16_bf16(b0, qr[d0], p0, 0, 0, 0);
-                p1 = __builtin_amdgcn_mfma_f32_32x32x16_bf16(b1, qr[d0], p1, 0, 0, 0); }
-        }
-        bf16x8 vreg[8];
-#pragma unroll
-        for (int i = 0; i < 8; ++i) { int kp = kb0 + stride * (8 * i + (lane >> 3)); kp = kp < 0 ? 0 : (kp > SEQ - 1 ? SEQ - 1 : kp);
-            vreg[i] = *(const bf16x8*)(base + (size_t)kp * QKV_LD + 2048 + h * 64 + (lane & 7) * 8); }
-        const bool clsok = (cls < 0) || ((r32 & 3) == cls);
-#pragma unroll
-        for (int r = 0; r < 16; ++r) {
-            const int kpa = kb0 + stride * crow(r, hi), kpb = kpa + 32 * stride;
-            const int da = kpa - pq, db = kpb - pq;
-            const bool va = clsok && kpa >= 0 && kpa < SEQ && da <= lim && da >= -lim;
-            const bool vbb = clsok && kpb >= 0 && kpb < SEQ && db <= lim && db >= -lim;
-            p0[r] = va ? p0[r] : -1e30f; p1[r] = vbb ? p1[r] : -1e30f;
-        }
-        const float pmax = rowmax32(p0, p1);
-        const float mn = fmaxf(m_reg, pmax), alpha = __builtin_amdgcn_exp2f(m_reg - mn);
-        m_reg = mn;
-        float ps = 0.f;
-#pragma unroll
-        for (int r = 0; r < 16; ++r) { p0[r] = __builtin_amdgcn_exp2f(p0[r] - mn); p1[r] = __builtin_amdgcn_exp2f(p1[r] - mn); ps += p0[r] + p1[r]; }
-        { auto rr = __builtin_amdgcn_permlane32_swap(__float_as_uint(ps), __float_as_uint(ps), false, false); ps = __uint_as_float(rr[0]) + __uint_as_float(rr[1]); }
-        l_reg = l_reg * alpha + ps;
-        if (hi == 0) ws[32 + r32] = alpha;
-        bf16x8 pa0, pa1, pa2, pa3;
-        ATT_PK4(p0, 0, pa0); ATT_PK4(p0, 8, pa1); ATT_PK4(p1, 0, pa2); ATT_PK4(p1, 8, pa3);
-#pragma unroll
-        for (int i = 0; i < 8; ++i) *(LAS bf16x8*)(vl + v_st<2>(8 * i + (lane >> 3), (lane & 7) * 8)) = vreg[i];
-        asm volatile("s_waitcnt lgkmcnt(0)" ::: "memory");
-#pragma unroll
-        for (int d = 0; d < 2; ++d)
-#pragma unroll
-            for (int r = 0; r < 16; ++r) o[d][r] *= ws[32 + crow(r, hi)];
-        pv_all<2>(o, vb, pa0, pa1, pa2, pa3);
+    for (int ti = 0; ti < 19; ti += 2) {
+        DIL_STEP(kA, kB, ti);
+        if (ti + 1 < 19) DIL_STEP(kB, kA, ti + 1);
     }
     float rli[16];
     row_recip(l_reg, ws, r32, hi, rli);
@@ -681,8 +672,10 @@
 #pragma unroll
         for (int d = 0; d < 2; ++d) dst[d * 32] = f2bf(o[d][r] * rli[r]); }
 }
-
-__device__ __forceinline__ void row_pass(const Frame& F, const float* xin, float* xout, const bf16_t* br, const float* g, bf16_t* xn) {
+#undef DIL_LOADK
+#undef DIL_STEP
+
+__device__ __forceinline__ void row_pass(const Frame& F, const bf16_t* xb_in, const bf16_t* br, const float* g, bf16_t* xb_out, float* rs_out, float* fout) {
     const int gw = blockIdx.x * NWAVES + F.wave, NGW = F.G * NWAVES, lane = F.lane;
     f32x4_t gv[4];
 #pragma unroll
@@ -690,21 +683,25 @@
     for (int m = gw; m < MTOK; m += NGW) {
         f32x4_t bv[4], xv[4]; float s = 0.f;
 #pragma unroll
-        for (int j = 0; j < 4; ++j) { const u32x2_t w = *(const u32x2_t*)(br + (size_t)m * DM + 256 * j + 4 * lane);
+        for (int j = 0; j < 4; ++j) { const u32x2_t w = *(const u32x2_t*)(br + (size_t)m * DM + 256 * j + 4 * lane), xw = *(const u32x2_t*)(xb_in + (size_t)m * DM + 256 * j + 4 * lane);
             bv[j][0] = __uint_as_float(w.x << 16); bv[j][1] = __uint_as_float(w.x & 0xffff0000u); bv[j][2] = __uint_as_float(w.y << 16); bv[j][3] = __uint_as_float(w.y & 0xffff0000u);
-            xv[j] = *(const f32x4_t*)(xin + (size_t)m * DM + 256 * j + 4 * lane);
+            xv[j][0] = __uint_as_float(xw.x << 16); xv[j][1] = __uint_as_float(xw.x & 0xffff0000u); xv[j][2] = __uint_as_float(xw.y << 16); xv[j][3] = __uint_as_float(xw.y & 0xffff0000u);
             s += (bv[j][0] * bv[j][0] + bv[j][1] * bv[j][1]) + (bv[j][2] * bv[j][2] + bv[j][3] * bv[j][3]); }
         const float rb = 1.0f / sqrtf(wave_sum(s) * (1.0f / DM) + NORM_EPS);
-        float s2 = 0.f;
-#pragma unroll
-        for (int j = 0; j < 4; ++j) { xv[j] = xv[j] + bv[j] * rb * gv[j];
-            *(f32x4_t*)(xout + (size_t)m * DM + 256 * j + 4 * lane) = xv[j];
-            s2 += (xv[j][0] * xv[j][0] + xv[j][1] * xv[j][1]) + (xv[j][2] * xv[j][2] + xv[j][3] * xv[j][3]); }
-        if (xn) {
+#pragma unroll
+        for (int j = 0; j < 4; ++j) xv[j] = xv[j] + bv[j] * rb * gv[j];
+        if (fout) {
+#pragma unroll
+            for (int j = 0; j < 4; ++j) *(f32x4_t*)(fout + (size_t)m * DM + 256 * j + 4 * lane) = xv[j];
+        } else {
+            float s2 = 0.f;
+#pragma unroll
+            for (int j = 0; j < 4; ++j) { u32x2_t w; w.x = pg8::cvt_pk_bf16(xv[j][0], xv[j][1]); w.y = pg8::cvt_pk_bf16(xv[j][2], xv[j][3]);
+                *(u32x2_t*)(xb_out + (size_t)m * DM + 256 * j + 4 * lane) = w;
+                const float a0 = __uint_as_float(w.x << 16), a1 = __uint_as_float(w.x & 0xffff0000u), a2 = __uint_as_float(w.y << 16), a3 = __uint_as_float(w.y & 0xffff0000u);
+                s2 += (a0 * a0 + a1 * a1) + (a2 * a2 + a3 * a3); }
             const float rx = 1.0f / sqrtf(wave_sum(s2) * (1.0f / DM) + NORM_EPS);
-#pragma unroll
-            for (int j = 0; j < 4; ++j) { u32x2_t w; w.x = pg8::cvt_pk_bf16(xv[j][0] * rx, xv[j][1] * rx); w.y = pg8::cvt_pk_bf16(xv[j][2] * rx, xv[j][3] * rx);
-                *(u32x2_t*)(xn + (size_t)m * DM + 256 * j + 4 * lane) = w; }
+            if (lane == 0) rs_out[m] = rx;
         }
     }
 }
@@ -719,6 +716,14 @@
 }
 
 __constant__ float ROPE_INV[24] = {1.000000000e+00f, 1.939227447e-01f, 3.760603093e-02f, 7.292664737e-03f, 1.414213562e-03f, 2.742481757e-04f, 5.318295897e-05f, 1.031338538e-05f, 1.000000000e+00f, 4.403666027e-01f, 1.939227447e-01f, 8.539710029e-02f, 3.760603093e-02f, 1.656044008e-02f, 7.292664737e-03f, 3.211445995e-03f, 1.414213562e-03f, 6.227724219e-04f, 2.742481757e-04f, 1.207697374e-04f, 5.318295897e-05f, 2.341999896e-05f, 1.031338538e-05f, 4.541670481e-06f};
+__device__ __forceinline__ void cast_row(const float* src, bf16_t* dst, float* rs, int lane) {
+    float s = 0.f;
+#pragma unroll
+    for (int j = 0; j < 4; ++j) { const f32x4_t v = *(const f32x4_t*)(src + 256 * j + 4 * lane); s += (v[0] * v[0] + v[1] * v[1]) + (v[2] * v[2] + v[3] * v[3]);
+        u32x2_t w; w.x = pg8::cvt_pk_bf16(v[0], v[1]); w.y = pg8::cvt_pk_bf16(v[2], v[3]); *(u32x2_t*)(dst + 256 * j + 4 * lane) = w; }
+    const float r = 1.0f / sqrtf(wave_sum(s) * (1.0f / DM) + NORM_EPS);
+    if (lane == 0) *rs = r;
+}
 __device__ __forceinline__ int orig16(int p) { return (p & 3) | ((p & 4) << 1) | ((p & 8) >> 1); }
 __device__ __forceinline__ int origkr(int p) { return (p & 3) + 4 * (p >> 3) + 16 * ((p >> 2) & 1); }
 constexpr int N_WKINDS = 9;
@@ -779,7 +784,7 @@
         while (r >= witems(kind)) { r -= witems(kind); ++kind; }
         prep_item(F, l, kind, r, scr, F.lane);
     }
-    for (int m = gw; m < MTOK; m += NGW) norm_row(F.x() + (size_t)m * DM, F.XN() + (size_t)m * DM, F.lane);
+    for (int m = gw; m < MTOK; m += NGW) cast_row(F.x() + (size_t)m * DM, F.XB() + (size_t)m * DM, F.RS() + m, F.lane);
     for (int m = gw; m < MEMTOK; m += NGW) norm_row(F.mem() + (size_t)m * DM, F.MEMN() + (size_t)m * DM, F.lane);
     const int gt = blockIdx.x * (NWAVES * 64) + F.tid, NGT = F.G * NWAVES * 64;
     for (int i = gt; i < MTOK * 24; i += NGT) {
@@ -820,28 +825,33 @@
     __syncthreads();
     XcdBarrier bar = xcd_barrier_post((unsigned*)(ws + WS_CTL) + 4096, misc_lds + 8);
 
-    for (int ph = args.ph_lo; ph < args.ph_hi; ++ph) {
+    int ph = args.ph_lo, rep = 0;
+    while (ph < args.ph_hi) {
         { int t_ = threadIdx.x; asm volatile("" : "+v"(t_)); F.tid = t_; F.lane = t_ & 63; F.wave = __builtin_amdgcn_readfirstlane(t_ >> 6); const __attribute__((address_space(4))) Args* a_ = ap; asm volatile("" : "+s"(a_)); F.a = a_; }
         int l = 0, k = -1;
         if (ph == 0) k = -1; else if (ph <= 2) { k = -2; l = ph - 1; } else { l = (ph - 3) / 12; k = (ph - 3) % 12; }
+#ifndef PROBE_MASK
+#define PROBE_MASK 0
+#endif
+        const int nrep = (k >= 0 && ((PROBE_MASK >> k) & 1)) ? 2 : 1;
         if (k == -1) {
 #ifndef NO_PRO
             prologue(F);
 #endif
         } else if (k == -2 || k == 3 || k == 5 || k == 7 || k == 10) {
             pg8::Gemm g; pg8::EpiPlain E; int c = (int)blockIdx.x;
-            if (k == -2) { g = pg8::Gemm{F.MEMN(), wptr(F, l, W_MKV), MEMTOK, 512, DM, DM}; E = pg8::EpiPlain{F.MKV() + (size_t)l * MEMTOK * 512, 512}; c = (c + 128 * l) % F.G; }
-            else if (k == 3) { g = pg8::Gemm{F.MIX(), wptr(F, l, W_OUT), MTOK, DM, DM, DM}; E = pg8::EpiPlain{F.BR(), DM}; }
-            else if (k == 5) { g = pg8::Gemm{F.XN(), wptr(F, l, W_MQ), MTOK, 256, DM, DM}; E = pg8::EpiPlain{F.MQ(), 256}; }
-            else if (k == 7) { g = pg8::Gemm{F.MO(), wptr(F, l, W_MO), MTOK, DM, 256, 256}; E = pg8::EpiPlain{F.BR(), DM}; }
-            else { g = pg8::Gemm{F.H(), wptr(F, l, W_DN), MTOK, DM, DFF, DFF}; E = pg8::EpiPlain{F.BR(), DM}; }
+            if (k == -2) { g = pg8::Gemm{F.MEMN(), wptr(F, l, W_MKV), MEMTOK, 512, DM, DM}; E = pg8::EpiPlain{F.MKV() + (size_t)l * MEMTOK * 512, 512, nullptr}; c = (c + 128 * l) % F.G; }
+            else if (k == 3) { g = pg8::Gemm{F.MIX(), wptr(F, l, W_OUT), MTOK, DM, DM, DM}; E = pg8::EpiPlain{F.BR(), DM, nullptr}; }
+            else if (k == 5) { g = pg8::Gemm{F.XB(), wptr(F, l, W_MQ), MTOK, 256, DM, DM}; E = pg8::EpiPlain{F.MQ(), 256, F.RS()}; }
+            else if (k == 7) { g = pg8::Gemm{F.MO(), wptr(F, l, W_MO), MTOK, DM, 256, 256}; E = pg8::EpiPlain{F.BR(), DM, nullptr}; }
+            else { g = pg8::Gemm{F.H(), wptr(F, l, W_DN), MTOK, DM, DFF, DFF}; E = pg8::EpiPlain{F.BR(), DM, nullptr}; }
             pg8::StaticOrder S; S.init(g.M, g.N, F.G, c);
 #ifndef NO_PLAIN
             pg8::gemm_phase<pg8::EpiPlain, pg8::StaticOrder, true, true>(F.lds, g, S, E);
 #endif
         } else if (k == 0) {
-            pg8::Gemm g{F.XN(), wptr(F, l, W_IN), MTOK, QKV_LD, DM, DM}; pg8::StaticOrder S; S.init(MTOK, QKV_LD, F.G, (int)blockIdx.x);
-            pg8::EpiQKV E{F.QKV(), F.ropeP(), F.ropeC(), F.cqssq(), F.ckvssq()};
+            pg8::Gemm g{F.XB(), wptr(F, l, W_IN), MTOK, QKV_LD, DM, DM}; pg8::StaticOrder S; S.init(MTOK, QKV_LD, F.G, (int)blockIdx.x);
+            pg8::EpiQKV E{F.QKV(), F.ropeP(), F.ropeC(), F.cqssq(), F.ckvssq(), F.RS()};
 #ifndef NO_QKV
             pg8::gemm_phase<pg8::EpiQKV, pg8::StaticOrder, true, true>(F.lds, g, S, E);
 #endif
@@ -860,23 +870,32 @@
 #endif
  }
         } else if (k == 2) {
+#ifndef PROBE_SUB
+#define PROBE_SUB 7
+#endif
+            const int sub = (rep + 1 < nrep) ? PROBE_SUB : 7;
 #ifndef NO_A
+            if (sub & 1) {
 #pragma unroll 1
-            for (int i = 0; i < 2; ++i) { const int u = 2 * F.vcu + i; unit_A(F, l, u >> 5, (u >> 3) & 3, u & 7); }
+            for (int i = 0; i < 2; ++i) { const int u = 2 * F.vcu + i; unit_A(F, l, u >> 5, (u >> 3) & 3, u & 7); } }
 #endif
 #ifndef NO_C
+            if (sub & 2) {
 #pragma unroll 1
-            for (int i = 0; i < 2; ++i) { const int u = 2 * F.vcu + i; unit_C(F, u >> 5, (u >> 3) & 3, u & 7); }
+            for (int i = 0; i < 2; ++i) { const int u = 2 * F.vcu + i; unit_C(F, u >> 5, (u >> 3) & 3, u & 7); } }
 #endif
             __syncthreads();
 #ifndef NO_B
+            if (sub & 4) {
 #pragma unroll 1
-            for (int i = 0; i < 2; ++i) { const int w = (F.vcu * NWAVES + F.wave) + 2048 * i; dil_unit(F, w >> 8, (w >> 6) & 3, (w >> 4) & 3, w & 15); }
+            for (int i = 0; i < 2; ++i) { const int w = (F.vcu * NWAVES + F.wave) + 2048 * i; dil_unit(F, w >> 8, (w >> 6) & 3, (w >> 4) & 3, w & 15); } }
 #endif
         } else if (k == 4 || k == 8 || k == 11) {
             const float* g = F.gains() + (size_t)l * 7 * DM + (k == 4 ? 1 : (k == 8 ? 4 : 6)) * DM;
 #ifndef NO_ROW
-            row_pass(F, (k == 4 && l == 0) ? F.x() : F.out(), F.out(), F.BR(), g, (k == 11 && l == DEPTH - 1) ? nullptr : F.XN());
+            const bool last = (k == 11 && l == DEPTH - 1);
+            if (rep + 1 < nrep) row_pass(F, F.XB(), F.BR(), g, F.MIX(), F.cqssq(), last ? (float*)F.QKV() : nullptr);
+            else row_pass(F, F.XB(), F.BR(), g, F.XB(), F.RS(), last ? F.out() : nullptr);
 #endif
         } else if (k == 6) {
 #ifndef NO_M
@@ -884,15 +903,17 @@
             for (int i = 0; i < 2; ++i) { const int u = 2 * F.vcu + i; unit_M(F, l, u >> 5, (u >> 3) & 3, u & 7); }
 #endif
         } else if (k == 9) {
-            pg8::Gemm g{F.XN(), wptr(F, l, W_GU), MTOK, 2 * DFF, DM, DM}; pg8::StaticOrder S; S.init(MTOK, 2 * DFF, F.G, (int)blockIdx.x);
-            pg8::EpiSwiGLU E{F.H()};
+            pg8::Gemm g{F.XB(), wptr(F, l, W_GU), MTOK, 2 * DFF, DM, DM}; pg8::StaticOrder S; S.init(MTOK, 2 * DFF, F.G, (int)blockIdx.x);
+            pg8::EpiSwiGLU E{F.H(), F.RS()};
 #ifndef NO_GU
             pg8::gemm_phase<pg8::EpiSwiGLU, pg8::StaticOrder, true, true>(F.lds, g, S, E);
 #endif
         }
+        if (rep + 1 < nrep) { xcd_barrier(bar); ++rep; continue; }
         if (ph + 1 < args.ph_hi && !(ph == 1 || ph == 2)) {
             if (ph == 0) { __threadfence(); grid.sync(); } else xcd_barrier(bar);
         }
+        ++ph; rep = 0;
     }
 }
 
```
